# Kernel optimization log

Hardware: AMD Instinct MI355X
Metric: run time of the kernel (lower is better)

## Reference

```python
"""Two layers of a hybrid decoder trunk with three parallel, gated token-mixer branches.

Per layer (sandwich-normalised single mixer sub-layer, then a per-layer input embedding):
  h = RMSNorm_pre(x)
  one combined input projection h @ w_in, columns partitioned into
    A: chunked causal gMLP spatial gating     (u, v, SiLU gate path)
    B: sliding-window GQA with attention sinks (q, k, v, SiLU gate path), partial rotary
    C: chunkwise-parallel mLSTM                (q, k, v, input gate, forget gate, output gate, SiLU gate path)
    merge gates: one D_MODEL-wide sigmoid gate per branch
  each branch output * silu(gate path) -> own projection to D_MODEL -> gated sum -> w_out
  x = x + RMSNorm_post(.)
  x = x + sigmoid(x @ ple_gate) * RMSNorm(p[i] @ ple_proj)

Inputs: x (BATCH, SEQ, D_MODEL) f32, p (DEPTH, BATCH, SEQ, 256) f32, positions (BATCH, SEQ) int32,
per-layer parameters stacked on a leading DEPTH axis. Output: (BATCH, SEQ, D_MODEL).
"""
import jax, jax.numpy as jnp
from jax import lax

D_MODEL = 4096
BATCH = 4
SEQ = 2048
DEPTH = 2

PLE_DIM = 256
N_BRANCHES = 3
BRANCH_WIDTH = D_MODEL // 2
GMLP_CHUNK = 128
GMLP_GROUPS = 8
SWA_HEAD_DIM = 64
SWA_Q_HEADS = BRANCH_WIDTH // SWA_HEAD_DIM
SWA_KV_HEADS = 4
SWA_WINDOW = 128
SWA_BLOCK = 128
ROT_DIM = SWA_HEAD_DIM // 4
ROPE_THETA = 500000.0
MLSTM_HEADS = 4
MLSTM_V_DIM = BRANCH_WIDTH // MLSTM_HEADS
MLSTM_QK_DIM = MLSTM_V_DIM // 2
MLSTM_CHUNK = 64
GATE_SOFTCAP = 15.0
NORM_EPS = 1e-6
NEG_INF = -1e30

SPLIT_SIZES = (
    BRANCH_WIDTH, BRANCH_WIDTH, BRANCH_WIDTH,
    SWA_Q_HEADS * SWA_HEAD_DIM, SWA_KV_HEADS * SWA_HEAD_DIM,
    SWA_KV_HEADS * SWA_HEAD_DIM, BRANCH_WIDTH,
    MLSTM_HEADS * MLSTM_QK_DIM, MLSTM_HEADS * MLSTM_QK_DIM,
    MLSTM_HEADS * MLSTM_V_DIM, MLSTM_HEADS, MLSTM_HEADS,
    BRANCH_WIDTH, BRANCH_WIDTH,
    N_BRANCHES * D_MODEL,
)
N_IN = sum(SPLIT_SIZES)


def rms_norm(x, g):
    xf = x.astype(jnp.float32)
    y = xf * lax.rsqrt(jnp.mean(xf * xf, axis=-1, keepdims=True) + NORM_EPS)
    return (y * g.astype(jnp.float32)).astype(x.dtype)


def layer_norm(x, g, b):
    xf = x.astype(jnp.float32)
    mu = jnp.mean(xf, axis=-1, keepdims=True)
    var = jnp.mean(jnp.square(xf - mu), axis=-1, keepdims=True)
    y = (xf - mu) * lax.rsqrt(var + NORM_EPS)
    return (y * g.astype(jnp.float32) + b.astype(jnp.float32)).astype(x.dtype)


def softcap(z):
    return GATE_SOFTCAP * jnp.tanh(z / GATE_SOFTCAP)


def apply_partial_rope(t, cos, sin):
    half = ROT_DIM // 2
    t1 = t[..., :half].astype(jnp.float32)
    t2 = t[..., half:ROT_DIM].astype(jnp.float32)
    rot = jnp.concatenate([t1 * cos - t2 * sin, t2 * cos + t1 * sin], axis=-1).astype(t.dtype)
    return jnp.concatenate([rot, t[..., ROT_DIM:]], axis=-1)


def gmlp_branch(u, v, ln_g, ln_b, ws, bs):
    B, S, W = v.shape
    nc = S // GMLP_CHUNK
    u = jax.nn.gelu(u, approximate=False)
    v = layer_norm(jax.nn.gelu(v, approximate=False), ln_g, ln_b)
    vg = v.reshape(B, nc, GMLP_CHUNK, GMLP_GROUPS, W // GMLP_GROUPS)
    w_causal = jnp.tril(ws)
    mixed = jnp.einsum('gts,bnsgc->bntgc', w_causal, vg) + bs.T[None, None, :, :, None]
    return u * mixed.reshape(B, S, W)


def swa_branch(q, k, v, sinks, cos, sin):
    B, S, _ = q.shape
    G = SWA_Q_HEADS // SWA_KV_HEADS
    nb = S // SWA_BLOCK
    q = apply_partial_rope(q.reshape(B, S, SWA_Q_HEADS, SWA_HEAD_DIM), cos, sin)
    k = apply_partial_rope(k.reshape(B, S, SWA_KV_HEADS, SWA_HEAD_DIM), cos, sin)
    v = v.reshape(B, S, SWA_KV_HEADS, SWA_HEAD_DIM)
    qb = q.reshape(B, nb, SWA_BLOCK, SWA_KV_HEADS, G, SWA_HEAD_DIM)

    def band(t):
        tp = jnp.pad(t, ((0, 0), (SWA_BLOCK, 0), (0, 0), (0, 0)))
        tp = tp.reshape(B, nb + 1, SWA_BLOCK, SWA_KV_HEADS, SWA_HEAD_DIM)
        return jnp.concatenate([tp[:, :-1], tp[:, 1:]], axis=2)

    kb, vb = band(k), band(v)
    s = jnp.einsum('bnqhgd,bnkhd->bnhgqk', qb, kb).astype(jnp.float32) * (SWA_HEAD_DIM ** -0.5)
    qi = jnp.arange(SWA_BLOCK)[:, None]
    kj = jnp.arange(2 * SWA_BLOCK)[None, :]
    diff = qi + SWA_BLOCK - kj
    local = (diff >= 0) & (diff < SWA_WINDOW)
    not_pad = (jnp.arange(nb)[:, None, None] > 0) | (kj >= SWA_BLOCK)[None]
    mask = local[None] & not_pad
    s = jnp.where(mask[None, :, None, None], s, NEG_INF)
    sink = sinks.astype(jnp.float32).reshape(SWA_KV_HEADS, G)[None, None, :, :, None, None]
    sink = jnp.broadcast_to(sink, s.shape[:-1] + (1,))
    probs = jax.nn.softmax(jnp.concatenate([s, sink], axis=-1), axis=-1)[..., :-1]
    o = jnp.einsum('bnhgqk,bnkhd->bnqhgd', probs.astype(v.dtype), vb)
    return o.reshape(B, S, SWA_Q_HEADS * SWA_HEAD_DIM)


def mlstm_chunkwise(q, k, v, ig, lf):
    B, S, H, dk = q.shape
    dv = v.shape[-1]
    L = MLSTM_CHUNK
    nc = S // L

    def to_chunks(t):
        if t.ndim == 4:
            return t.reshape(B, nc, L, H, t.shape[-1]).transpose(1, 0, 3, 2, 4)
        return t.reshape(B, nc, L, H).transpose(1, 0, 3, 2)

    causal = jnp.tril(jnp.ones((L, L), dtype=bool))

    def step(carry, xs):
        C, n, m = carry
        qc, kc, vc, ic, fc = xs
        b = jnp.cumsum(fc, axis=-1)
        log_d = b[..., :, None] - b[..., None, :] + ic[..., None, :]
        log_d = jnp.where(causal, log_d, NEG_INF)
        m_inter = b + m[..., None]
        m_t = jnp.maximum(m_inter, jnp.max(log_d, axis=-1))
        s = jnp.einsum('bhqd,bhkd->bhqk', qc, kc) * jnp.exp(log_d - m_t[..., None])
        a = jnp.exp(m_inter - m_t)
        num = jnp.einsum('bhqk,bhkv->bhqv', s, vc) + a[..., None] * jnp.einsum('bhqd,bhdv->bhqv', qc, C)
        den = jnp.sum(s, axis=-1) + a * jnp.einsum('bhqd,bhd->bhq', qc, n)
        h = num / jnp.maximum(jnp.abs(den), jnp.exp(-m_t))[..., None]
        g = b[..., -1]
        w_log = g[..., None] - b + ic
        m_new = jnp.maximum(g + m, jnp.max(w_log, axis=-1))
        w = jnp.exp(w_log - m_new[..., None])
        decay = jnp.exp(g + m - m_new)
        C = decay[..., None, None] * C + jnp.einsum('bhl,bhld,bhlv->bhdv', w, kc, vc)
        n = decay[..., None] * n + jnp.einsum('bhl,bhld->bhd', w, kc)
        return (C, n, m_new), h

    init = (jnp.zeros((B, H, dk, dv), jnp.float32), jnp.zeros((B, H, dk), jnp.float32),
            jnp.zeros((B, H), jnp.float32))
    _, hs = lax.scan(step, init, (to_chunks(q), to_chunks(k), to_chunks(v), to_chunks(ig), to_chunks(lf)))
    return hs.transpose(1, 0, 3, 2, 4).reshape(B, S, H, dv)


def mlstm_branch(q, k, v, i_pre, f_pre, o_pre, ib, fb, norm_g):
    B, S, _ = q.shape
    qf = q.reshape(B, S, MLSTM_HEADS, MLSTM_QK_DIM).astype(jnp.float32) * (MLSTM_QK_DIM ** -0.5)
    kf = k.reshape(B, S, MLSTM_HEADS, MLSTM_QK_DIM).astype(jnp.float32)
    vf = v.reshape(B, S, MLSTM_HEADS, MLSTM_V_DIM).astype(jnp.float32)
    ig = softcap(i_pre.astype(jnp.float32) + ib.astype(jnp.float32))
    lf = jax.nn.log_sigmoid(softcap(f_pre.astype(jnp.float32) + fb.astype(jnp.float32)))
    h = mlstm_chunkwise(qf, kf, vf, ig, lf)
    h = h * lax.rsqrt(jnp.mean(h * h, axis=-1, keepdims=True) + NORM_EPS)
    h = h.reshape(B, S, MLSTM_HEADS * MLSTM_V_DIM) * norm_g.astype(jnp.float32)
    return h.astype(o_pre.dtype) * jax.nn.sigmoid(o_pre)


def split_columns(proj):
    idx, acc = [], 0
    for sz in SPLIT_SIZES[:-1]:
        acc += sz
        idx.append(acc)
    return jnp.split(proj, idx, axis=-1)


def hybrid_layer(x, p_l, cos, sin, norm_pre, w_in, gmlp_ln_g, gmlp_ln_b, gmlp_ws, gmlp_bs,
                 attn_sinks, mlstm_ib, mlstm_fb, mlstm_norm_g, w_branch, w_out, norm_post,
                 ple_proj, ple_norm, ple_gate):
    B, S, D = x.shape
    h = rms_norm(x, norm_pre)
    proj = jnp.einsum('bsd,dn->bsn', h, w_in)
    (a_u, a_v, a_z, b_q, b_k, b_v, b_z,
     c_q, c_k, c_v, c_i, c_f, c_o, c_z, gates) = split_columns(proj)
    y_a = gmlp_branch(a_u, a_v, gmlp_ln_g, gmlp_ln_b, gmlp_ws, gmlp_bs) * jax.nn.silu(a_z)
    y_b = swa_branch(b_q, b_k, b_v, attn_sinks, cos, sin) * jax.nn.silu(b_z)
    y_c = mlstm_branch(c_q, c_k, c_v, c_i, c_f, c_o, mlstm_ib, mlstm_fb, mlstm_norm_g) * jax.nn.silu(c_z)
    ys = jnp.stack([y_a, y_b, y_c], axis=2)
    br = jnp.einsum('bsjc,jcd->bsjd', ys, w_branch)
    g = jax.nn.sigmoid(gates.reshape(B, S, N_BRANCHES, D))
    mixed = jnp.sum(g * br, axis=2)
    x = x + rms_norm(jnp.einsum('bsd,de->bse', mixed, w_out), norm_post)
    e = rms_norm(jnp.einsum('bsp,pd->bsd', p_l, ple_proj), ple_norm)
    x = x + jax.nn.sigmoid(jnp.einsum('bsd,de->bse', x, ple_gate)) * e
    return x


def setup_inputs(seed: int = 0) -> dict:
    key = jax.random.key(seed)
    ks = jax.random.split(key, 20)

    def nrm(k, shape, scale):
        return jax.random.normal(k, shape, jnp.float32) * scale

    x = nrm(ks[0], (BATCH, SEQ, D_MODEL), 1.0)
    p = nrm(ks[1], (DEPTH, BATCH, SEQ, PLE_DIM), 1.0)
    start = jax.random.randint(ks[2], (BATCH, 1), 0, 4096, dtype=jnp.int32)
    positions = start + jnp.arange(SEQ, dtype=jnp.int32)[None, :]
    norm_pre = 1.0 + nrm(ks[3], (DEPTH, D_MODEL), 0.05)
    w_in = nrm(ks[4], (DEPTH, D_MODEL, N_IN), D_MODEL ** -0.5)
    gmlp_ln_g = 1.0 + nrm(ks[5], (DEPTH, BRANCH_WIDTH), 0.05)
    gmlp_ln_b = nrm(ks[6], (DEPTH, BRANCH_WIDTH), 0.02)
    gmlp_ws = nrm(ks[7], (DEPTH, GMLP_GROUPS, GMLP_CHUNK, GMLP_CHUNK), GMLP_CHUNK ** -0.5)
    gmlp_bs = 1.0 + nrm(ks[8], (DEPTH, GMLP_GROUPS, GMLP_CHUNK), 0.05)
    attn_sinks = nrm(ks[9], (DEPTH, SWA_Q_HEADS), 0.5)
    mlstm_ib = nrm(ks[10], (DEPTH, MLSTM_HEADS), 0.1)
    mlstm_fb = jnp.linspace(3.0, 6.0, MLSTM_HEADS, dtype=jnp.float32)[None, :] + nrm(ks[11], (DEPTH, MLSTM_HEADS), 0.1)
    mlstm_norm_g = 1.0 + nrm(ks[12], (DEPTH, BRANCH_WIDTH), 0.05)
    w_branch = nrm(ks[13], (DEPTH, N_BRANCHES, BRANCH_WIDTH, D_MODEL), BRANCH_WIDTH ** -0.5)
    w_out = nrm(ks[14], (DEPTH, D_MODEL, D_MODEL), D_MODEL ** -0.5)
    norm_post = 1.0 + nrm(ks[15], (DEPTH, D_MODEL), 0.05)
    ple_proj = nrm(ks[16], (DEPTH, PLE_DIM, D_MODEL), PLE_DIM ** -0.5)
    ple_norm = 1.0 + nrm(ks[17], (DEPTH, D_MODEL), 0.05)
    ple_gate = nrm(ks[18], (DEPTH, D_MODEL, D_MODEL), D_MODEL ** -0.5)
    return {'x': x, 'p': p, 'positions': positions, 'norm_pre': norm_pre, 'w_in': w_in,
            'gmlp_ln_g': gmlp_ln_g, 'gmlp_ln_b': gmlp_ln_b, 'gmlp_ws': gmlp_ws, 'gmlp_bs': gmlp_bs,
            'attn_sinks': attn_sinks, 'mlstm_ib': mlstm_ib, 'mlstm_fb': mlstm_fb,
            'mlstm_norm_g': mlstm_norm_g, 'w_branch': w_branch, 'w_out': w_out,
            'norm_post': norm_post, 'ple_proj': ple_proj, 'ple_norm': ple_norm, 'ple_gate': ple_gate}


def reference(x, p, positions, norm_pre, w_in, gmlp_ln_g, gmlp_ln_b, gmlp_ws, gmlp_bs,
              attn_sinks, mlstm_ib, mlstm_fb, mlstm_norm_g, w_branch, w_out, norm_post,
              ple_proj, ple_norm, ple_gate):
    inv_freq = ROPE_THETA ** (-jnp.arange(0, ROT_DIM, 2, dtype=jnp.float32) / ROT_DIM)
    ang = positions.astype(jnp.float32)[..., None] * inv_freq
    cos = jnp.cos(ang)[:, :, None, :]
    sin = jnp.sin(ang)[:, :, None, :]
    for i in range(DEPTH):
        x = hybrid_layer(x, p[i], cos, sin, norm_pre[i], w_in[i], gmlp_ln_g[i], gmlp_ln_b[i],
                         gmlp_ws[i], gmlp_bs[i], attn_sinks[i], mlstm_ib[i], mlstm_fb[i],
                         mlstm_norm_g[i], w_branch[i], w_out[i], norm_post[i],
                         ple_proj[i], ple_norm[i], ple_gate[i])
    return x
```

## Files before the change

kernel.hip:

```cpp
#include <hip/hip_runtime.h>
#include <cstdio>
#include <cstdint>

#define LAS __attribute__((address_space(3)))
#define GAS __attribute__((address_space(1)))
typedef unsigned short bf16_t;
typedef short bf16x8 __attribute__((ext_vector_type(8)));
typedef float f32x4 __attribute__((ext_vector_type(4)));
typedef float f32x2 __attribute__((ext_vector_type(2)));
typedef unsigned u32x4 __attribute__((ext_vector_type(4)));
typedef unsigned u32x2 __attribute__((ext_vector_type(2)));

typedef GAS float gfloat; typedef GAS bf16_t gbf16; typedef GAS int gint; typedef GAS char gchar; typedef GAS unsigned char guchar; typedef GAS unsigned gunsigned;
typedef GAS f32x4 gf32x4; typedef GAS f32x2 gf32x2; typedef GAS u32x4 gu32x4; typedef GAS u32x2 gu32x2;
constexpr int M_ROWS = 8192, SEQ = 2048, DM = 4096, BW = 2048, NLAYER = 2;
constexpr int N_IN = 31240, IF_COL = 14848;
constexpr int NT_IN = 123;
constexpr int N_IN_T = NT_IN * 256;
constexpr float NORM_EPS = 1e-6f;

__device__ __forceinline__ unsigned cvt_pk_bf16(float lo, float hi) { unsigned r; asm("v_cvt_pk_bf16_f32 %0, %1, %2" : "=v"(r) : "v"(lo), "v"(hi)); return r; }
__device__ __forceinline__ float bf_lo(unsigned w) { return __uint_as_float(w << 16); }
__device__ __forceinline__ float bf_hi(unsigned w) { return __uint_as_float(w & 0xffff0000u); }
__device__ __forceinline__ float bf1(bf16_t b) { return __uint_as_float(((unsigned)b) << 16); }
__device__ __forceinline__ float fsigmoid(float x) { return __builtin_amdgcn_rcpf(1.0f + __expf(-x)); }
__device__ __forceinline__ float wave_sum(float v) {
#pragma unroll
    for (int o = 1; o < 64; o <<= 1) v += __shfl_xor(v, o);
    return v;
}
__device__ __forceinline__ f32x2 gelu_pk(f32x2 v) {
    const f32x2 av = __builtin_elementwise_abs(v), d = av * 0.2316418882f + 1.0f;
    f32x2 t; t.x = __builtin_amdgcn_rcpf(d.x); t.y = __builtin_amdgcn_rcpf(d.y);
    f32x2 q = t * 0.5307027145f + (-0.7265760135f); q = q * t + 0.7107068705f; q = q * t + (-0.142248368f); q = q * t + 0.127414796f; q = q * t;
    const f32x2 s = (v * v) * (-0.72134752044f);
    f32x2 e; e.x = __builtin_amdgcn_exp2f(s.x); e.y = __builtin_amdgcn_exp2f(s.y);
    const f32x2 m = v * (q * e), r = v - m;
    f32x2 o; o.x = v.x < 0.f ? m.x : r.x; o.y = v.y < 0.f ? m.y : r.y; return o;
}
#define LAUNDER_V(x) asm volatile("" : "+v"(x))
#define LAUNDER_S(x) asm volatile("" : "+s"(x))
#define LDS_WAIT() asm volatile("s_waitcnt lgkmcnt(0)" ::: "memory")
#define VM_WAIT() asm volatile("s_waitcnt vmcnt(0)" ::: "memory")
#define MFMA16(a, b, c) __builtin_amdgcn_mfma_f32_16x16x32_bf16((a), (b), (c), 0, 0, 0)

#define XB_TMO      128
#define XB_XCNT(j)  (256  + 64 * (j))
#define XB_XSUB(j)  (1280 + 64 * (j))
#define XB_XGEN(j)  (2304 + 64 * (j))
#define XB_TOP      3328
#define XB_TOPGEN   3392
#define XCD_BAR_WORDS 3456
#define XB_SPIN_CAP (1u << 18)
__device__ __forceinline__ unsigned xb_ld(unsigned* p)              { return __hip_atomic_load(p, __ATOMIC_RELAXED, __HIP_MEMORY_SCOPE_AGENT); }
__device__ __forceinline__ unsigned xb_add(unsigned* p, unsigned v) { return __hip_atomic_fetch_add(p, v, __ATOMIC_RELAXED, __HIP_MEMORY_SCOPE_AGENT); }
__device__ __forceinline__ unsigned xb_xcc_id() { return (unsigned)__builtin_amdgcn_s_getreg((3 << 11) | 20) & 0xFu; }
#define XB_SPIN(cond, bar) do { unsigned _sp = 0; while (cond) { __builtin_amdgcn_s_sleep(1); \
    if ((++_sp & 255u) == 0u) { if (xb_ld(&(bar)[XB_TMO])) break; if (_sp > XB_SPIN_CAP) { atomicAdd(&(bar)[XB_TMO], 1u); break; } } } } while (0)
struct XcdBarrier { unsigned* bar; unsigned x; volatile LAS unsigned* st; };
__device__ __forceinline__ XcdBarrier xcd_barrier_post(unsigned* bar, volatile LAS unsigned* st) {
    XcdBarrier b; b.bar = bar; b.x = xb_xcc_id(); b.st = st;
    if (threadIdx.x == 0) (void)xb_add(&bar[XB_XCNT(b.x)], 1u);
    return b;
}
__device__ __forceinline__ void xcd_barrier_complete(unsigned* bar, unsigned x, unsigned& nloc, unsigned& nx) {
    const unsigned G = gridDim.x * gridDim.y * gridDim.z;
    unsigned sum, cnt, mine, sp = 0u;
    for (;;) {
        sum = 0u; cnt = 0u; mine = 0u;
#pragma unroll
        for (unsigned j = 0; j < 16; ++j) { const unsigned c = xb_ld(&bar[XB_XCNT(j)]); sum += c; cnt += (c > 0u) ? 1u : 0u; mine = (j == x) ? c : mine; }
        if (sum == G) break;
        __builtin_amdgcn_s_sleep(1);
        if ((++sp & 255u) == 0u) { if (xb_ld(&bar[XB_TMO])) break; if (sp > XB_SPIN_CAP) { atomicAdd(&bar[XB_TMO], 1u); break; } }
    }
    nloc = mine > 0u ? mine : 1u; nx = cnt > 0u ? cnt : 1u;
}
__device__ __forceinline__ void xcd_barrier(const XcdBarrier& b) {
    asm volatile("s_waitcnt vmcnt(0)" ::: "memory");
    __syncthreads();
    if (threadIdx.x == 0) {
        unsigned* bar = b.bar;
        __builtin_amdgcn_s_waitcnt(0);
        unsigned nloc = b.st[0], nx = b.st[1];
        if (nloc == 0u) { xcd_barrier_complete(bar, b.x, nloc, nx); b.st[0] = nloc; b.st[1] = nx; }
        const unsigned old = xb_add(&bar[XB_XSUB(b.x)], 1u);
        const unsigned gen = old / nloc;
        if (old + 1u == (gen + 1u) * nloc) {
            __builtin_amdgcn_fence(__ATOMIC_RELEASE, "agent");
            asm volatile("s_waitcnt vmcnt(0)" ::: "memory");
            const unsigned og = xb_add(&bar[XB_TOP], 1u);
            const unsigned tg = og / nx;
            if (og + 1u == (tg + 1u) * nx) xb_add(&bar[XB_TOPGEN], 1u);
            else XB_SPIN(xb_ld(&bar[XB_TOPGEN]) == tg, bar);
            __builtin_amdgcn_fence(__ATOMIC_ACQUIRE, "agent");
            xb_add(&bar[XB_XGEN(b.x)], 1u);
            asm volatile("s_waitcnt vmcnt(0)" ::: "memory");
        } else {
            XB_SPIN(xb_ld(&bar[XB_XGEN(b.x)]) == gen, bar);
            __builtin_amdgcn_fence(__ATOMIC_ACQUIRE, "agent");
            asm volatile("s_waitcnt vmcnt(0)" ::: "memory");
        }
    }
    __syncthreads();
}
#define EPIIN_NS 0
#define EPI_NS16 0
#define EPI_NS32 0

namespace pg8 {
constexpr int BM = 256, BK = 64, HALF = 128, HTB = HALF * BK * 2, STAGE_BYTES = 8 * HTB, NXCD = 8, WGM = 8;
__host__ __device__ __forceinline__ int lds_byte(int r, int c) { const int st = (r >> 4) * 2 + (c >> 5), rr = r & 15, cc = c & 31, ob = rr * 64 + cc * 2; return st * 1024 + (ob ^ (((ob >> 9) & 1) << 5)); }
__host__ __device__ __forceinline__ void stage_rc(int b, int& R, int& C) { const int st = b / 1024, sb = b % 1024, swz = sb ^ (((sb >> 9) & 1) << 5); R = (st >> 1) * 16 + swz / 64; C = (st & 1) * 32 + (swz % 64) / 2; }
__host__ __device__ __forceinline__ int perm32(int rho) { const int n = rho >> 4, i = rho & 15; return 8 * (i >> 2) + 4 * n + (i & 3); }

struct Unit { int pm, pn, seg; };

struct TileOrder {
    int nM, nN, nwg, G, c;
    __device__ __forceinline__ void init(int nM_, int nN_, int G_, int c_) { nM = nM_; nN = nN_; nwg = nM * nN; G = G_; c = c_; }
    __device__ __forceinline__ bool tile(int i, int& pm, int& pn) const {
        const long L = (long)i * G + c; if (L >= nwg) return false;
        int wgid = (int)L; { const int q = nwg / NXCD, r = nwg % NXCD, xcd = wgid % NXCD, off = wgid / NXCD; wgid = (xcd < r ? xcd * (q + 1) : r * (q + 1) + (xcd - r) * q) + off; }
        const int nig = WGM * nN, gid = wgid / nig, fm = gid * WGM, gsz = (nM - fm) < WGM ? (nM - fm) : WGM;
        pm = fm + ((wgid % nig) % gsz); pn = (wgid % nig) / gsz; return true;
    }
};
struct SchedPlain {
    TileOrder T; const gchar* A; const gchar* B; size_t astep, bstep;
    __device__ __forceinline__ bool next(int i, Unit& u) const { u.seg = 0; return T.tile(i, u.pm, u.pn); }
    __device__ __forceinline__ const gchar* a_ptr(const Unit& u) const { return A + (size_t)u.pm * astep; }
    __device__ __forceinline__ const gchar* b_ptr(const Unit& u) const { return B + (size_t)u.pn * bstep; }
};
struct SchedBranch {
    TileOrder T; const gchar* A; const gchar* B; size_t astep, bstep, aseg, bseg;
    __device__ __forceinline__ bool next(int i, Unit& u) const { const int t = i / 3; u.seg = i - 3 * t; return T.tile(t, u.pm, u.pn); }
    __device__ __forceinline__ const gchar* a_ptr(const Unit& u) const { return A + (size_t)u.seg * aseg + (size_t)u.pm * astep; }
    __device__ __forceinline__ const gchar* b_ptr(const Unit& u) const { return B + (size_t)u.seg * bseg + (size_t)u.pn * bstep; }
};

template <class Epi, class Sched>
__device__ __forceinline__ void gemm_phase(LAS unsigned char* lds, const int K, const int lda, const int ldb, const Sched& S, const Epi& E) {
    int tid = threadIdx.x; LAUNDER_V(tid);
    const int wid = __builtin_amdgcn_readfirstlane(tid >> 6), lane = tid & 63, wr = wid >> 2, wc = wid & 3, fr = lane & 15, fq = lane >> 4;
    const int nt = K / BK;
    unsigned voffA, voffB;
    { int R, C; stage_rc(tid * 16, R, C); const int Rb = Epi::PERM ? ((R & ~31) + perm32(R & 31)) : R;
      voffA = (unsigned)(R * lda + C) * 2u; voffB = (unsigned)(Rb * ldb + C) * 2u; }
    const unsigned qstepA = 64u * (unsigned)lda * 2u, qstepB = 64u * (unsigned)ldb * 2u;
    const size_t kstep = (size_t)(BK * 2);
    const size_t hstepA = (size_t)HALF * lda * 2, hstepB = (size_t)HALF * ldb * 2;
    const unsigned ldsw = (unsigned)wid * 1024u;
    const int aoff = lds_byte(wr * 64 + fr, fq * 8), boff = lds_byte(wc * 32 + fr, fq * 8);
#define PG8_SA(b, h) (((b) * 2 + (h)) * HTB)
#define PG8_SB(b, h) ((4 + (b) * 2 + (h)) * HTB)
#define PG8_STAGE(bufoff, gbase, voff) do { _Pragma("unroll") for (int _i = 0; _i < 2; ++_i) \
        __builtin_amdgcn_global_load_lds((const gunsigned*)((const gchar*)(gbase) + (size_t)_i * q##voff + (voff)), (LAS unsigned*)(lds + (bufoff) + ldsw + _i * 8192), 16, 0, 0); } while (0)
#define qvoffA qstepA
#define qvoffB qstepB
#define PG8_LDA(dst, b, h) do { _Pragma("unroll") for (int m = 0; m < 4; ++m) _Pragma("unroll") for (int k = 0; k < 2; ++k) dst[m][k] = *(const LAS bf16x8*)(lds + PG8_SA(b, h) + aoff + m * 2048 + k * 1024); } while (0)
#define PG8_LDB(dst, b, h) do { _Pragma("unroll") for (int n = 0; n < 2; ++n) _Pragma("unroll") for (int k = 0; k < 2; ++k) dst[n][k] = *(const LAS bf16x8*)(lds + PG8_SB(b, h) + boff + n * 2048 + k * 1024); } while (0)
#define PG8_MMA(ai, bj, At, Bt) do { __builtin_amdgcn_s_setprio(1); _Pragma("unroll") for (int m = 0; m < 4; ++m) _Pragma("unroll") for (int n = 0; n < 2; ++n) _Pragma("unroll") for (int k = 0; k < 2; ++k) \
        acc[ai][bj][m][n] = __builtin_amdgcn_mfma_f32_16x16x32_bf16(Bt[n][k], At[m][k], acc[ai][bj][m][n], 0, 0, 0); __builtin_amdgcn_s_setprio(0); } while (0)
#define PG8_WAIT_V(n) asm volatile("s_waitcnt vmcnt(" #n ")" ::: "memory")
#define PG8_WAIT_VR() do { if constexpr (Epi::NS == 16) asm volatile("s_waitcnt vmcnt(24)" ::: "memory"); else if constexpr (Epi::NS == 32) asm volatile("s_waitcnt vmcnt(40)" ::: "memory"); else asm volatile("s_waitcnt vmcnt(8)" ::: "memory"); } while (0)
#define PG8_WAIT_L(n) asm volatile("s_waitcnt lgkmcnt(" #n ")" ::: "memory")
#define PG8_BAR __builtin_amdgcn_s_barrier()
#define PG8_SCHED __builtin_amdgcn_sched_barrier(0)
    Unit cur, nxt; int ui = 0; bool relax_next = false;
    if (!S.next(0, cur)) return;
    f32x4 acc[2][2][4][2];
#pragma unroll
    for (int a = 0; a < 2; ++a)
#pragma unroll
        for (int b = 0; b < 2; ++b)
#pragma unroll
            for (int m = 0; m < 4; ++m)
#pragma unroll
                for (int n = 0; n < 2; ++n) acc[a][b][m][n] = (f32x4){0.f, 0.f, 0.f, 0.f};
    bf16x8 At[4][2], B0[2][2], B1[2][2];
    const gchar* cA = S.a_ptr(cur); const gchar* cB = S.b_ptr(cur);
    PG8_STAGE(PG8_SB(0, 0), cB, voffB); PG8_STAGE(PG8_SB(0, 1), cB + hstepB, voffB); PG8_STAGE(PG8_SA(0, 0), cA, voffA); PG8_STAGE(PG8_SA(0, 1), cA + hstepA, voffA);
    if (wr == 1) PG8_BAR;
    PG8_WAIT_V(2); PG8_BAR;
    PG8_STAGE(PG8_SB(1, 0), cB + kstep, voffB); PG8_STAGE(PG8_SA(1, 0), cA + kstep, voffA); PG8_STAGE(PG8_SB(1, 1), cB + hstepB + kstep, voffB);
    PG8_WAIT_V(6); PG8_BAR;
    for (;;) {
        const bool has_next = S.next(ui + 1, nxt);
        const gchar* nA = has_next ? S.a_ptr(nxt) : cA; const gchar* nB = has_next ? S.b_ptr(nxt) : cB;
        for (int t = 0; t < nt; t += 2) {
            const bool last = (t == nt - 2); const bool relax = Epi::NS > 0 && (t == 0) && relax_next;
            const gchar* a1 = cA + (size_t)(t + 1) * kstep;
            const gchar* a2 = last ? nA : cA + (size_t)(t + 2) * kstep; const gchar* b2 = last ? nB : cB + (size_t)(t + 2) * kstep;
            const gchar* a3 = a2 + kstep; const gchar* b3 = b2 + kstep;
            PG8_LDB(B0, 0, 0); PG8_LDB(B1, 0, 1); PG8_SCHED; PG8_LDA(At, 0, 0); PG8_STAGE(PG8_SA(1, 1), a1 + hstepA, voffA);
            if (relax) PG8_WAIT_VR(); else PG8_WAIT_V(8); PG8_WAIT_L(0); PG8_BAR; PG8_MMA(0, 0, At, B0); PG8_MMA(0, 1, At, B1); PG8_BAR; PG8_SCHED;
            PG8_LDA(At, 0, 1); PG8_STAGE(PG8_SB(0, 0), b2, voffB); PG8_STAGE(PG8_SB(0, 1), b2 + hstepB, voffB); PG8_STAGE(PG8_SA(0, 0), a2, voffA);
            if (relax) PG8_WAIT_VR(); else PG8_WAIT_V(8); PG8_WAIT_L(0); PG8_BAR; PG8_MMA(1, 0, At, B0); PG8_MMA(1, 1, At, B1); PG8_BAR; PG8_SCHED;
            PG8_LDB(B0, 1, 0); PG8_LDB(B1, 1, 1); PG8_SCHED; PG8_LDA(At, 1, 0); PG8_STAGE(PG8_SA(0, 1), a2 + hstepA, voffA);
            PG8_WAIT_V(8); PG8_WAIT_L(0); PG8_BAR; PG8_MMA(0, 0, At, B0); PG8_MMA(0, 1, At, B1); PG8_BAR; PG8_SCHED;
            PG8_LDA(At, 1, 1); PG8_STAGE(PG8_SB(1, 0), b3, voffB); PG8_STAGE(PG8_SB(1, 1), b3 + hstepB, voffB); PG8_STAGE(PG8_SA(1, 0), a3, voffA);
            PG8_WAIT_V(8); PG8_WAIT_L(0); PG8_BAR; PG8_MMA(1, 0, At, B0); PG8_MMA(1, 1, At, B1); PG8_BAR; PG8_SCHED;
        }
        if (wr == 0) PG8_BAR;
        { const int ln_ = (int)__builtin_amdgcn_mbcnt_hi(~0u, __builtin_amdgcn_mbcnt_lo(~0u, 0u)); E(acc, cur, wr, wc, ln_ & 15, ln_ >> 4); } relax_next = E.relax(cur);
        if (!has_next) break;
        if (!E.keep(cur)) {
#pragma unroll
            for (int a = 0; a < 2; ++a)
#pragma unroll
                for (int b = 0; b < 2; ++b)
#pragma unroll
                    for (int m = 0; m < 4; ++m)
#pragma unroll
                        for (int n = 0; n < 2; ++n) acc[a][b][m][n] = (f32x4){0.f, 0.f, 0.f, 0.f};
        }
        cur = nxt; cA = nA; cB = nB; ++ui;
        if (wr == 1) PG8_BAR;
    }
    PG8_WAIT_V(0);
    PG8_BAR;
#undef PG8_SA
#undef PG8_SB
#undef PG8_STAGE
#undef qvoffA
#undef qvoffB
#undef PG8_LDA
#undef PG8_LDB
#undef PG8_MMA
#undef PG8_WAIT_V
#undef PG8_WAIT_VR
#undef PG8_WAIT_L
#undef PG8_BAR
#undef PG8_SCHED
}
}

constexpr size_t MiB = 1u << 20;
constexpr size_t WS_CTL = 0, CTL_ZERO_BYTES = 1 * MiB;
constexpr int CW_BAR = 4096;
constexpr size_t CTL_SSQ1 = 256 * 1024;
constexpr size_t SZ_WIN = (size_t)N_IN_T * DM * 2, SZ_WBR = (size_t)3 * DM * BW * 2, SZ_WSQ = (size_t)DM * DM * 2, SZ_WPP = (size_t)DM * 256 * 2;
constexpr size_t WS_WIN = 2 * MiB;
constexpr size_t WS_WBR = WS_WIN + 2 * SZ_WIN;
constexpr size_t WS_WOUT = WS_WBR + 2 * SZ_WBR;
constexpr size_t WS_WPG = WS_WOUT + 2 * SZ_WSQ;
constexpr size_t WS_WPP = WS_WPG + 2 * SZ_WSQ;
constexpr size_t SZ_ROWS_BW = (size_t)M_ROWS * BW * 2, SZ_ROWS_D = (size_t)M_ROWS * DM * 2;
constexpr size_t WS_XB = WS_WPP + 2 * SZ_WPP;
constexpr size_t WS_PB = WS_XB + SZ_ROWS_D;
constexpr size_t WS_CS = WS_PB + (size_t)2 * M_ROWS * 256 * 2;
constexpr size_t WS_SSQ0 = WS_CS + (size_t)M_ROWS * 16 * 4;
constexpr size_t WS_AU = WS_SSQ0 + (size_t)M_ROWS * 4;
constexpr size_t WS_AV = WS_AU + SZ_ROWS_BW, WS_AZ = WS_AV + SZ_ROWS_BW, WS_BQ = WS_AZ + SZ_ROWS_BW;
constexpr size_t WS_BK = WS_BQ + SZ_ROWS_BW;
constexpr size_t WS_BV = WS_BK + (size_t)M_ROWS * 256 * 2;
constexpr size_t WS_BZ = WS_BV + (size_t)M_ROWS * 256 * 2;
constexpr size_t WS_CQ = WS_BZ + SZ_ROWS_BW;
constexpr size_t WS_CK = WS_CQ + (size_t)M_ROWS * 1024 * 2;
constexpr size_t WS_CV = WS_CK + (size_t)M_ROWS * 1024 * 2;
constexpr size_t WS_CO = WS_CV + SZ_ROWS_BW, WS_CZ = WS_CO + SZ_ROWS_BW;
constexpr size_t WS_G = WS_CZ + SZ_ROWS_BW;
constexpr size_t WS_IF = WS_G + (size_t)M_ROWS * 12288 * 2;
constexpr size_t WS_LNP = WS_IF + (size_t)M_ROWS * 8 * 4;
constexpr size_t WS_YA = WS_LNP + (size_t)M_ROWS * 32 * 8;
constexpr size_t WS_NUM = WS_YA + 3 * SZ_ROWS_BW;
constexpr size_t WS_SSQC = WS_NUM + SZ_ROWS_BW;
constexpr size_t WS_DN = WS_SSQC + (size_t)M_ROWS * 64 * 4;
constexpr size_t WS_MIX = WS_DN + (size_t)M_ROWS * 4 * 4;
constexpr size_t WS_OUT = WS_MIX + SZ_ROWS_D;
constexpr size_t WS_OUTP = WS_OUT + SZ_ROWS_D;
constexpr size_t WS_ERAW = WS_OUTP + (size_t)M_ROWS * 64 * 4;
constexpr size_t WS_ERP = WS_ERAW + SZ_ROWS_D;
constexpr size_t WS_RSO = WS_ERP + (size_t)M_ROWS * 64 * 4;
constexpr size_t WS_RSE = WS_RSO + (size_t)M_ROWS * 4;
constexpr size_t WS_X1B = WS_RSE + (size_t)M_ROWS * 4;
constexpr size_t WS_END = WS_X1B + SZ_ROWS_D;
static_assert(WS_WIN % 256 == 0 && WS_XB % 256 == 0 && WS_AU % 256 == 0 && WS_G % 256 == 0 && WS_YA % 256 == 0 && WS_MIX % 256 == 0 && WS_X1B % 256 == 0, "alignment");

#ifndef EPIIN_NT
#define EPIIN_NT 0
#endif
#if EPIIN_NT
#define EPIIN_STORE(v, p) __builtin_nontemporal_store((v), (p))
#else
#define EPIIN_STORE(v, p) (*(p) = (v))
#endif
#ifndef EPI_NS16
#define EPI_NS16 16
#endif
#ifndef EPI_NS32
#define EPI_NS32 32
#endif
#ifndef EPIIN_NS
#define EPIIN_NS 16
#endif
namespace pg8 {
struct EpiIn {
    static constexpr bool PERM = true; static constexpr int NS = EPIIN_NS;
    __device__ __forceinline__ bool relax(const Unit& u) const { return u.pn < 122; }
    const gfloat* ssq; guchar* ws;
    __device__ __forceinline__ bool keep(const Unit&) const { return false; }
    __device__ __forceinline__ void operator()(f32x4 (&acc)[2][2][4][2], const Unit& u, int wr, int wc, int fr, int fq) const {
        const int pn = u.pn; const int row0 = u.pm * BM + wr * 64 + fr;
        size_t off; int ldc, t0, act; float sc = 1.f;
        if (pn < 8)        { off = WS_AU; ldc = 2048; t0 = 0; act = 1; }
        else if (pn < 16)  { off = WS_AV; ldc = 2048; t0 = 8; act = 5; }
        else if (pn < 24)  { off = WS_AZ; ldc = 2048; t0 = 16; act = 2; }
        else if (pn < 32)  { off = WS_BQ; ldc = 2048; t0 = 24; act = 0; }
        else if (pn < 33)  { off = WS_BK; ldc = 256; t0 = 32; act = 0; }
        else if (pn < 34)  { off = WS_BV; ldc = 256; t0 = 33; act = 0; }
        else if (pn < 42)  { off = WS_BZ; ldc = 2048; t0 = 34; act = 2; }
        else if (pn < 46)  { off = WS_CQ; ldc = 1024; t0 = 42; act = 0; sc = 0.0625f; }
        else if (pn < 50)  { off = WS_CK; ldc = 1024; t0 = 46; act = 0; }
        else if (pn < 58)  { off = WS_CV; ldc = 2048; t0 = 50; act = 0; }
        else if (pn < 66)  { off = WS_CO; ldc = 2048; t0 = 58; act = 3; }
        else if (pn < 74)  { off = WS_CZ; ldc = 2048; t0 = 66; act = 2; }
        else if (pn < 122) { off = WS_G; ldc = 12288; t0 = 74; act = 3; }
        else               { off = WS_IF; ldc = 8; t0 = 122; act = 4; }
        const int col0 = (pn - t0) * BM + wc * 32 + 8 * fq;
        if (act == 4) {
            if (wc == 0 && fq == 0) {
                gfloat* dst = (gfloat*)(ws + off);
#pragma unroll
                for (int ai = 0; ai < 2; ++ai)
#pragma unroll
                    for (int m = 0; m < 4; ++m) { const int row = row0 + ai * HALF + m * 16; const float rs = rsqrtf(ssq[row] * (1.0f / DM) + NORM_EPS);
                        *(gf32x4*)(dst + (size_t)row * 8) = acc[ai][0][m][0] * rs; *(gf32x4*)(dst + (size_t)row * 8 + 4) = acc[ai][0][m][1] * rs; }
            }
            return;
        }
        gbf16* base = (gbf16*)(ws + off);
#pragma unroll
        for (int ai = 0; ai < 2; ++ai)
#pragma unroll
            for (int m = 0; m < 4; ++m) {
                const int row = row0 + ai * HALF + m * 16; const float rs = rsqrtf(ssq[row] * (1.0f / DM) + NORM_EPS) * sc;
                gbf16* rowp = base + (size_t)row * ldc + col0; float ls = 0.f, lq = 0.f;
#pragma unroll
                for (int bj = 0; bj < 2; ++bj) {
                    f32x4 v0 = acc[ai][bj][m][0] * rs, v1 = acc[ai][bj][m][1] * rs;
                    if (act == 1 || act == 5) {
                        f32x2 a = gelu_pk((f32x2){v0[0], v0[1]}), b = gelu_pk((f32x2){v0[2], v0[3]}), c = gelu_pk((f32x2){v1[0], v1[1]}), d = gelu_pk((f32x2){v1[2], v1[3]});
                        v0 = (f32x4){a.x, a.y, b.x, b.y}; v1 = (f32x4){c.x, c.y, d.x, d.y};
                        if (act == 5) { ls += (v0[0] + v0[1]) + (v0[2] + v0[3]) + (v1[0] + v1[1]) + (v1[2] + v1[3]);
                            lq += (v0[0] * v0[0] + v0[1] * v0[1]) + (v0[2] * v0[2] + v0[3] * v0[3]) + (v1[0] * v1[0] + v1[1] * v1[1]) + (v1[2] * v1[2] + v1[3] * v1[3]); }
                    } else if (act == 2) {
#pragma unroll
                        for (int j = 0; j < 4; ++j) { v0[j] = v0[j] * fsigmoid(v0[j]); v1[j] = v1[j] * fsigmoid(v1[j]); }
                    } else if (act == 3) {
#pragma unroll
                        for (int j = 0; j < 4; ++j) { v0[j] = fsigmoid(v0[j]); v1[j] = fsigmoid(v1[j]); }
                    }
                    u32x4 w; w.x = cvt_pk_bf16(v0[0], v0[1]); w.y = cvt_pk_bf16(v0[2], v0[3]); w.z = cvt_pk_bf16(v1[0], v1[1]); w.w = cvt_pk_bf16(v1[2], v1[3]);
                    EPIIN_STORE(w, (gu32x4*)(rowp + bj * HALF));
                }
                if (act == 5) {
                    ls += __shfl_xor(ls, 16); ls += __shfl_xor(ls, 32); lq += __shfl_xor(lq, 16); lq += __shfl_xor(lq, 32);
                    if (fq == 0) *(gf32x2*)(ws + WS_LNP + ((size_t)row * 32 + (pn - 8) * 4 + wc) * 8) = (f32x2){ls, lq};
                }
            }
    }
};
struct EpiBranch {
    static constexpr bool PERM = true; static constexpr int NS = EPI_NS16;
    __device__ __forceinline__ bool relax(const Unit& u) const { return u.seg == 2; }
    const gbf16* G; gbf16* MIX;
    __device__ __forceinline__ bool keep(const Unit& u) const { return u.seg != 2; }
    __device__ __forceinline__ void operator()(f32x4 (&acc)[2][2][4][2], const Unit& u, int wr, int wc, int fr, int fq) const {
        const int row0 = u.pm * BM + wr * 64 + fr, col0 = u.pn * BM + wc * 32 + 8 * fq; const int seg = u.seg;
#pragma unroll
        for (int ai = 0; ai < 2; ++ai)
#pragma unroll
            for (int m = 0; m < 4; ++m) {
                const int row = row0 + ai * HALF + m * 16; const gbf16* gp = G + (size_t)row * 12288 + seg * DM + col0;
#pragma unroll
                for (int bj = 0; bj < 2; ++bj) {
                    const u32x4 ga = *(const gu32x4*)(gp + bj * HALF);
                    float f[8] = {bf_lo(ga.x), bf_hi(ga.x), bf_lo(ga.y), bf_hi(ga.y), bf_lo(ga.z), bf_hi(ga.z), bf_lo(ga.w), bf_hi(ga.w)};
#pragma unroll
                    for (int j = 0; j < 8; ++j) f[j] = fmaxf(f[j], 1e-20f);
                    if (seg != 2) {
                        const u32x4 gb = *(const gu32x4*)(gp + DM + bj * HALF);
                        const float h[8] = {bf_lo(gb.x), bf_hi(gb.x), bf_lo(gb.y), bf_hi(gb.y), bf_lo(gb.z), bf_hi(gb.z), bf_lo(gb.w), bf_hi(gb.w)};
#pragma unroll
                        for (int j = 0; j < 8; ++j) f[j] = f[j] * __builtin_amdgcn_rcpf(fmaxf(h[j], 1e-20f));
                    }
                    f32x4 v0 = acc[ai][bj][m][0], v1 = acc[ai][bj][m][1];
                    v0 = v0 * (f32x4){f[0], f[1], f[2], f[3]}; v1 = v1 * (f32x4){f[4], f[5], f[6], f[7]};
                    if (seg != 2) { acc[ai][bj][m][0] = v0; acc[ai][bj][m][1] = v1; }
                    else { u32x4 w; w.x = cvt_pk_bf16(v0[0], v0[1]); w.y = cvt_pk_bf16(v0[2], v0[3]); w.z = cvt_pk_bf16(v1[0], v1[1]); w.w = cvt_pk_bf16(v1[2], v1[3]);
                        *(gu32x4*)(MIX + (size_t)row * DM + col0 + bj * HALF) = w; }
                }
                if (m == 3) asm volatile("" ::: "memory");
            }
    }
};
struct EpiSq {
    static constexpr bool PERM = true; static constexpr int NS = EPI_NS16;
    __device__ __forceinline__ bool relax(const Unit&) const { return true; }
    gbf16* O; gfloat* P;
    __device__ __forceinline__ bool keep(const Unit&) const { return false; }
    __device__ __forceinline__ void operator()(f32x4 (&acc)[2][2][4][2], const Unit& u, int wr, int wc, int fr, int fq) const {
        const int row0 = u.pm * BM + wr * 64 + fr, col0 = u.pn * BM + wc * 32 + 8 * fq;
#pragma unroll
        for (int ai = 0; ai < 2; ++ai)
#pragma unroll
            for (int m = 0; m < 4; ++m) {
                const int row = row0 + ai * HALF + m * 16; float q = 0.f;
#pragma unroll
                for (int bj = 0; bj < 2; ++bj) {
                    const f32x4 v0 = acc[ai][bj][m][0], v1 = acc[ai][bj][m][1];
                    q += (v0[0] * v0[0] + v0[1] * v0[1]) + (v0[2] * v0[2] + v0[3] * v0[3]) + (v1[0] * v1[0] + v1[1] * v1[1]) + (v1[2] * v1[2] + v1[3] * v1[3]);
                    u32x4 w; w.x = cvt_pk_bf16(v0[0], v0[1]); w.y = cvt_pk_bf16(v0[2], v0[3]); w.z = cvt_pk_bf16(v1[0], v1[1]); w.w = cvt_pk_bf16(v1[2], v1[3]);
                    if (O) *(gu32x4*)(O + (size_t)row * DM + col0 + bj * HALF) = w; else asm volatile("" :: "v"(w));
                }
                q += __shfl_xor(q, 16); q += __shfl_xor(q, 32);
                if (fq == 0) P[(size_t)row * 64 + u.pn * 4 + wc] = q;
            }
    }
};
struct EpiPle {
    static constexpr bool PERM = false; static constexpr int NS = EPI_NS32;
    __device__ __forceinline__ bool relax(const Unit&) const { return true; }
    const gfloat* XIN; gfloat* XOUT; gbf16* XB; const gbf16* OUT; const gbf16* ERAW; const gfloat* RSO; const gfloat* RSE; const gfloat* npost; const gfloat* pnorm; gfloat* SSQN; int last;
    __device__ __forceinline__ bool keep(const Unit&) const { return false; }
    __device__ __forceinline__ void operator()(f32x4 (&acc)[2][2][4][2], const Unit& u, int wr, int wc, int fr, int fq) const {
        const int row0 = u.pm * BM + wr * 64 + fr, col0 = u.pn * BM + wc * 32 + 4 * fq;
#pragma unroll
        for (int ai = 0; ai < 2; ++ai)
#pragma unroll
            for (int m = 0; m < 4; ++m) {
                const int row = row0 + ai * HALF + m * 16; const float rso = RSO[row], rse = RSE[row]; float q = 0.f; const size_t ro = (size_t)row * DM;
#pragma unroll
                for (int bj = 0; bj < 2; ++bj)
#pragma unroll
                    for (int n = 0; n < 2; ++n) {
                        const int col = col0 + bj * HALF + n * 16;
                        const f32x4 x = *(const gf32x4*)(XIN + ro + col); const u32x2 ob = *(const gu32x2*)(OUT + ro + col), eb = *(const gu32x2*)(ERAW + ro + col);
                        const f32x4 np = *(const gf32x4*)(npost + col), pn = *(const gf32x4*)(pnorm + col);
                        const f32x4 o = {bf_lo(ob.x), bf_hi(ob.x), bf_lo(ob.y), bf_hi(ob.y)}, e = {bf_lo(eb.x), bf_hi(eb.x), bf_lo(eb.y), bf_hi(eb.y)};
                        const f32x4 a = acc[ai][bj][m][n]; f32x4 r;
#pragma unroll
                        for (int j = 0; j < 4; ++j) { const float x1 = x[j] + o[j] * rso * np[j]; r[j] = x1 + fsigmoid(a[j]) * (e[j] * rse * pn[j]); q += r[j] * r[j]; }
                        *(gf32x4*)(XOUT + ro + col) = r;
                        if (!last) { u32x2 w; w.x = cvt_pk_bf16(r[0], r[1]); w.y = cvt_pk_bf16(r[2], r[3]); *(gu32x2*)(XB + ro + col) = w; }
                    }
                if (!last) { q += __shfl_xor(q, 16); q += __shfl_xor(q, 32); if (fq == 0) (void)__hip_atomic_fetch_add(SSQN + row, q, __ATOMIC_RELAXED, __HIP_MEMORY_SCOPE_AGENT); }
                if (m & 1) asm volatile("" ::: "memory");
            }
    }
};
}

constexpr int LDS_BYTES = 147456;
constexpr int MISC_OFF = LDS_BYTES - 128;
constexpr int ARGS_OFF = LDS_BYTES - 512;
constexpr int NWAVES = 8, NTHREADS = 512;

struct Ctx {
    LAS unsigned char* lds; int tid, lane, wave, vcu, G, bx;
};

struct TrTile { const gfloat* W; const gfloat* kscale; gbf16* WT; int ldw, K; };
constexpr int TR_PER_LAYER = 7808 + 1536 + 1024 + 1024 + 64;
__device__ __forceinline__ TrTile tr_decode(int it, const gfloat* w_in, const gfloat* norm_pre, const gfloat* w_branch, const gfloat* w_out, const gfloat* ple_gate, const gfloat* ple_proj, guchar* ws) {
    const int l = it / TR_PER_LAYER; int r = it - l * TR_PER_LAYER; TrTile t; int kt, ntile;
    if (r < 7808) { kt = r / 244; ntile = r - kt * 244; const int src = ntile < 116 ? ntile * 128 : ntile * 128 + 8;
        t.ldw = N_IN; t.K = DM; t.W = w_in + (size_t)l * DM * N_IN + (size_t)kt * 128 * N_IN + src; t.kscale = norm_pre + l * DM + kt * 128;
        t.WT = (gbf16*)(ws + WS_WIN + (size_t)l * SZ_WIN) + (size_t)ntile * 128 * DM + kt * 128; return t; }
    r -= 7808; t.kscale = nullptr; t.ldw = DM;
    if (r < 1536) { const int j = r / 512; const int rr = r - j * 512; kt = rr / 32; ntile = rr - kt * 32; t.K = BW;
        t.W = w_branch + ((size_t)(l * 3 + j) * BW + (size_t)kt * 128) * DM + ntile * 128;
        t.WT = (gbf16*)(ws + WS_WBR + (size_t)l * SZ_WBR) + (size_t)j * DM * BW + (size_t)ntile * 128 * BW + kt * 128; return t; }
    r -= 1536;
    if (r < 2048) { const int which = r / 1024; const int rr = r - which * 1024; kt = rr / 32; ntile = rr - kt * 32; t.K = DM;
        t.W = (which ? ple_gate : w_out) + ((size_t)l * DM + (size_t)kt * 128) * DM + ntile * 128;
        t.WT = (gbf16*)(ws + (which ? WS_WPG : WS_WOUT) + (size_t)l * SZ_WSQ) + (size_t)ntile * 128 * DM + kt * 128; return t; }
    r -= 2048; kt = r / 32; ntile = r - kt * 32; t.K = 256;
    t.W = ple_proj + ((size_t)l * 256 + (size_t)kt * 128) * DM + ntile * 128;
    t.WT = (gbf16*)(ws + WS_WPP + (size_t)l * SZ_WPP) + (size_t)ntile * 128 * 256 + kt * 128; return t;
}
__device__ __forceinline__ void tr_run(const Ctx& F, int it0, int it1, int sk0, int sk1, int me, int nw, const gfloat* w_in, const gfloat* norm_pre, const gfloat* w_branch,
                                       const gfloat* w_out, const gfloat* ple_gate, const gfloat* ple_proj, guchar* ws) {
    int tid = F.tid; LAUNDER_V(tid);
    {
        constexpr int RS = 264; const int NIT = it1 - it0 - (sk1 - sk0);
        const int c4 = tid & 31, kr = tid >> 5, kc = tid & 15;
        f32x4 va[8], vb[8]; float ka[8], kb[8]; TrTile ta, tb;
#define TR_LOAD(T_, V_, K_, IT_) do { T_ = tr_decode(it0 + (IT_) + (((it0 + (IT_)) >= sk0) ? (sk1 - sk0) : 0), w_in, norm_pre, w_branch, w_out, ple_gate, ple_proj, ws); \
        _Pragma("unroll") for (int i = 0; i < 8; ++i) { V_[i] = *(const gf32x4*)(T_.W + (size_t)(i * 16 + kr) * T_.ldw + 4 * c4); K_[i] = T_.kscale ? T_.kscale[i * 16 + kr] : 1.0f; } } while (0)
#define TR_PUT(V_, K_) do { _Pragma("unroll") for (int i = 0; i < 8; ++i) { const f32x4 a = V_[i] * K_[i]; u32x2 w; w.x = cvt_pk_bf16(a[0], a[1]); w.y = cvt_pk_bf16(a[2], a[3]); \
        *(LAS u32x2*)(F.lds + (i * 16 + kr) * RS + c4 * 8) = w; } } while (0)
#define TR_GET(WT_, K_) do { _Pragma("unroll") for (int q = 0; q < 4; ++q) { const int n = 32 * q + (tid >> 4); const LAS bf16_t* s = (const LAS bf16_t*)(F.lds + (8 * kc) * RS + 2 * n); unsigned e[8]; \
        _Pragma("unroll") for (int j = 0; j < 8; ++j) e[j] = s[j * (RS / 2)]; \
        u32x4 o; o.x = e[0] | (e[1] << 16); o.y = e[2] | (e[3] << 16); o.z = e[4] | (e[5] << 16); o.w = e[6] | (e[7] << 16); \
        *(gu32x4*)(WT_ + (size_t)n * K_ + 8 * kc) = o; } } while (0)
        int it = me;
        if (it < NIT) TR_LOAD(ta, va, ka, it);
        if (it + nw < NIT) TR_LOAD(tb, vb, kb, it + nw);
        while (it < NIT) {
            { TR_PUT(va, ka); __syncthreads(); gbf16* wt = ta.WT; const int kk = ta.K;
              if (it + 2 * nw < NIT) TR_LOAD(ta, va, ka, it + 2 * nw);
              TR_GET(wt, kk); __syncthreads(); }
            it += nw; if (it >= NIT) break;
            { TR_PUT(vb, kb); __syncthreads(); gbf16* wt = tb.WT; const int kk = tb.K;
              if (it + 2 * nw < NIT) TR_LOAD(tb, vb, kb, it + 2 * nw);
              TR_GET(wt, kk); __syncthreads(); }
            it += nw;
        }
#undef TR_LOAD
#undef TR_PUT
#undef TR_GET
    }
}
constexpr int TR_DEFER0 = TR_PER_LAYER + 7808 + 1536, TR_DEFER1 = TR_DEFER0 + 2048;
__device__ __forceinline__ void p0_prologue(const Ctx& F, const gfloat* x, const gfloat* p, const gint* positions, const gfloat* norm_pre, const gfloat* w_in, const gfloat* w_branch,
                                            const gfloat* w_out, const gfloat* ple_gate, const gfloat* ple_proj, guchar* ws) {
    int tid = F.tid; LAUNDER_V(tid);
    tr_run(F, 0, NLAYER * TR_PER_LAYER, TR_DEFER0, TR_DEFER1, F.vcu, F.G, w_in, norm_pre, w_branch, w_out, ple_gate, ple_proj, ws);
    const int gt = F.vcu * NTHREADS + tid, NGT = F.G * NTHREADS;
    for (int i = gt; i < NLAYER * 256 * DM; i += NGT) { const int l = i / (256 * DM), rr = (i / DM) & 255, k = i & (DM - 1);
        float val = 0.f; if (rr < 8) val = w_in[(size_t)l * DM * N_IN + (size_t)k * N_IN + IF_COL + rr] * norm_pre[l * DM + k];
        ((gbf16*)(ws + WS_WIN + (size_t)l * SZ_WIN))[(size_t)(122 * 256 + rr) * DM + k] = (bf16_t)(cvt_pk_bf16(val, 0.f) & 0xffffu); }
    for (int i = gt; i < NLAYER * M_ROWS * 256 / 4; i += NGT) { const f32x4 a = ((const gf32x4*)p)[i]; u32x2 w; w.x = cvt_pk_bf16(a[0], a[1]); w.y = cvt_pk_bf16(a[2], a[3]); ((gu32x2*)(ws + WS_PB))[i] = w; }
    for (int i = gt; i < M_ROWS * 8; i += NGT) { const int row = i >> 3, j = i & 7; const float inv = powf(500000.0f, -(float)j * 0.125f); const float ang = (float)positions[row] * inv;
        gfloat* cs = (gfloat*)(ws + WS_CS) + (size_t)row * 16; cs[j] = cosf(ang); cs[8 + j] = sinf(ang); }
    { const int gw = F.vcu * NWAVES + F.wave, NGW = F.G * NWAVES;
      for (int m = gw; m < M_ROWS; m += NGW) { const gf32x4* xr = (const gf32x4*)(x + (size_t)m * DM) + F.lane; gu32x2* o = (gu32x2*)(ws + WS_XB + (size_t)m * DM * 2) + F.lane; float s = 0.f;
#pragma unroll
          for (int j = 0; j < 16; ++j) { const f32x4 a = xr[64 * j]; s += (a[0] * a[0] + a[1] * a[1]) + (a[2] * a[2] + a[3] * a[3]); u32x2 w; w.x = cvt_pk_bf16(a[0], a[1]); w.y = cvt_pk_bf16(a[2], a[3]); o[64 * j] = w; }
          s = wave_sum(s); if (F.lane == 0) ((gfloat*)(ws + WS_SSQ0))[m] = s; } }
}

__device__ __forceinline__ u32x2 pack4(const f32x4 v) { u32x2 w; w.x = cvt_pk_bf16(v[0], v[1]); w.y = cvt_pk_bf16(v[2], v[3]); return w; }
__device__ __forceinline__ bf16x8 mk_frag(const u32x2 lo, const u32x2 hi) { const u32x4 t = {lo.x, lo.y, hi.x, hi.y}; return __builtin_bit_cast(bf16x8, t); }
__device__ __forceinline__ bf16x8 frag_const(unsigned w) { const u32x4 t = {w, w, w, w}; return __builtin_bit_cast(bf16x8, t); }

constexpr int GM_WL = 0, GM_VT = 34816, GM_ST = 104448, GM_RS = 272;
__device__ __forceinline__ void gmlp_unit(const Ctx& F, int b, int n, int g, guchar* ws, const gfloat* ln_g, const gfloat* ln_b, const gfloat* wsp, const gfloat* bsp) {
    int tid = F.tid; LAUNDER_V(tid); const int lane = tid & 63, w = F.wave, r16 = lane & 15, q4 = lane >> 4;
    const int row0 = b * SEQ + n * 128, c0 = g * 256;
    const gbf16* AU = (const gbf16*)(ws + WS_AU); const gbf16* AV = (const gbf16*)(ws + WS_AV); const gbf16* AZ = (const gbf16*)(ws + WS_AZ); gbf16* YA = (gbf16*)(ws + WS_YA);
    if (tid < 128) { const gf32x2* pp = (const gf32x2*)(ws + WS_LNP) + (size_t)(row0 + tid) * 32; float s = 0.f, q = 0.f;
#pragma unroll 8
        for (int j = 0; j < 32; ++j) { const f32x2 t = pp[j]; s += t.x; q += t.y; }
        const float mu = s * (1.0f / BW); const float var = fmaxf(q * (1.0f / BW) - mu * mu, 0.f);
        *(LAS f32x2*)(F.lds + GM_ST + tid * 8) = (f32x2){mu, rsqrtf(var + NORM_EPS)}; }
#pragma unroll
    for (int k = 0; k < 8; ++k) { const int item = tid + 512 * k, t = item >> 5, ch = item & 31;
        f32x4 a = *(const gf32x4*)(wsp + ((size_t)(g * 128 + t)) * 128 + 4 * ch);
#pragma unroll
        for (int e = 0; e < 4; ++e) if (4 * ch + e > t) a[e] = 0.f;
        *(LAS u32x2*)(F.lds + GM_WL + t * GM_RS + ch * 8) = pack4(a); }
    __syncthreads();
#pragma unroll
    for (int k = 0; k < 8; ++k) { const int item = tid + 512 * k, s = item & 127, ch = item >> 7;
        const u32x4 raw = *(const gu32x4*)(AV + (size_t)(row0 + s) * BW + c0 + 8 * ch);
        const f32x4 g0 = *(const gf32x4*)(ln_g + c0 + 8 * ch), g1 = *(const gf32x4*)(ln_g + c0 + 8 * ch + 4), b0 = *(const gf32x4*)(ln_b + c0 + 8 * ch), b1 = *(const gf32x4*)(ln_b + c0 + 8 * ch + 4);
        const f32x2 st = *(const LAS f32x2*)(F.lds + GM_ST + s * 8);
        const float xv[8] = {bf_lo(raw.x), bf_hi(raw.x), bf_lo(raw.y), bf_hi(raw.y), bf_lo(raw.z), bf_hi(raw.z), bf_lo(raw.w), bf_hi(raw.w)};
        const float gg[8] = {g0[0], g0[1], g0[2], g0[3], g1[0], g1[1], g1[2], g1[3]}, bb[8] = {b0[0], b0[1], b0[2], b0[3], b1[0], b1[1], b1[2], b1[3]};
#pragma unroll
        for (int i = 0; i < 8; ++i) { const float y = (xv[i] - st.x) * st.y * gg[i] + bb[i];
            *(LAS bf16_t*)(F.lds + GM_VT + (8 * ch + i) * GM_RS + 2 * s) = (bf16_t)(cvt_pk_bf16(y, 0.f) & 0xffffu); } }
    __syncthreads();
    f32x4 acc[2][8];
#pragma unroll
    for (int m = 0; m < 2; ++m)
#pragma unroll
        for (int n8 = 0; n8 < 8; ++n8) acc[m][n8] = (f32x4){0.f, 0.f, 0.f, 0.f};
    bf16x8 af[2][4];
#pragma unroll
    for (int m = 0; m < 2; ++m)
#pragma unroll
        for (int ks = 0; ks < 4; ++ks) af[m][ks] = *(const LAS bf16x8*)(F.lds + GM_VT + (32 * w + 16 * m + r16) * GM_RS + ks * 64 + q4 * 16);
#pragma unroll
    for (int n8 = 0; n8 < 8; ++n8)
#pragma unroll
        for (int ks = 0; ks < 4; ++ks) if (ks <= n8 / 2) {
            const bf16x8 bfr = *(const LAS bf16x8*)(F.lds + GM_WL + (16 * n8 + r16) * GM_RS + ks * 64 + q4 * 16);
#pragma unroll
            for (int m = 0; m < 2; ++m) acc[m][n8] = MFMA16(af[m][ks], bfr, acc[m][n8]); }
#pragma unroll
    for (int n8 = 0; n8 < 8; ++n8) { const int t = 16 * n8 + r16; const float bsv = bsp[g * 128 + t]; const size_t ro = (size_t)(row0 + t) * BW + c0 + 32 * w + 4 * q4;
#pragma unroll
        for (int m = 0; m < 2; ++m) { const u32x2 ub = *(const gu32x2*)(AU + ro + 16 * m), zb = *(const gu32x2*)(AZ + ro + 16 * m);
            const f32x4 a = acc[m][n8] + bsv; f32x4 y;
            y[0] = a[0] * bf_lo(ub.x) * bf_lo(zb.x); y[1] = a[1] * bf_hi(ub.x) * bf_hi(zb.x); y[2] = a[2] * bf_lo(ub.y) * bf_lo(zb.y); y[3] = a[3] * bf_hi(ub.y) * bf_hi(zb.y);
            *(gu32x2*)(YA + ro + 16 * m) = pack4(y); } }
    __syncthreads();
}

constexpr int SW_KL = 0, SW_VT = 36864, SW_QL = 70656, SW_RS = 144, SW_VS = 528;
__device__ __forceinline__ void rope8(const u32x4 a, const u32x4 bq, const gfloat* cs, float scale, u32x4& o1, u32x4& o2) {
    const f32x4 c0 = *(const gf32x4*)cs, c1 = *(const gf32x4*)(cs + 4), s0 = *(const gf32x4*)(cs + 8), s1 = *(const gf32x4*)(cs + 12);
    const float t1[8] = {bf_lo(a.x), bf_hi(a.x), bf_lo(a.y), bf_hi(a.y), bf_lo(a.z), bf_hi(a.z), bf_lo(a.w), bf_hi(a.w)};
    const float t2[8] = {bf_lo(bq.x), bf_hi(bq.x), bf_lo(bq.y), bf_hi(bq.y), bf_lo(bq.z), bf_hi(bq.z), bf_lo(bq.w), bf_hi(bq.w)};
    const float cc[8] = {c0[0], c0[1], c0[2], c0[3], c1[0], c1[1], c1[2], c1[3]}, ss[8] = {s0[0], s0[1], s0[2], s0[3], s1[0], s1[1], s1[2], s1[3]};
    float r1[8], r2[8];
#pragma unroll
    for (int i = 0; i < 8; ++i) { r1[i] = (t1[i] * cc[i] - t2[i] * ss[i]) * scale; r2[i] = (t2[i] * cc[i] + t1[i] * ss[i]) * scale; }
    o1 = (u32x4){cvt_pk_bf16(r1[0], r1[1]), cvt_pk_bf16(r1[2], r1[3]), cvt_pk_bf16(r1[4], r1[5]), cvt_pk_bf16(r1[6], r1[7])};
    o2 = (u32x4){cvt_pk_bf16(r2[0], r2[1]), cvt_pk_bf16(r2[2], r2[3]), cvt_pk_bf16(r2[4], r2[5]), cvt_pk_bf16(r2[6], r2[7])};
}
__device__ __forceinline__ u32x4 scale8(const u32x4 a, float sc) {
    return (u32x4){cvt_pk_bf16(bf_lo(a.x) * sc, bf_hi(a.x) * sc), cvt_pk_bf16(bf_lo(a.y) * sc, bf_hi(a.y) * sc), cvt_pk_bf16(bf_lo(a.z) * sc, bf_hi(a.z) * sc), cvt_pk_bf16(bf_lo(a.w) * sc, bf_hi(a.w) * sc)};
}
__device__ __forceinline__ void swa_unit(const Ctx& F, int b, int n, int hk, guchar* ws, const gfloat* sinks) {
    int tid = F.tid; LAUNDER_V(tid); const int lane = tid & 63, w = F.wave, r16 = lane & 15, q4 = lane >> 4;
    const int r0 = b * SEQ + n * 128, kr0 = r0 - 128;
    const gbf16* BQ = (const gbf16*)(ws + WS_BQ); const gbf16* BK = (const gbf16*)(ws + WS_BK); const gbf16* BV = (const gbf16*)(ws + WS_BV); const gbf16* BZ = (const gbf16*)(ws + WS_BZ);
    gbf16* YB = (gbf16*)(ws + WS_YA) + (size_t)M_ROWS * BW; const gfloat* CS = (const gfloat*)(ws + WS_CS);
#pragma unroll
    for (int k = 0; k < 4; ++k) { const int item = tid + 512 * k, key = item >> 3, ch = item & 7; const bool pad = (n == 0 && key < 128);
        if (ch == 1) continue;
        const gbf16* src = BK + (size_t)(kr0 + key) * 256 + hk * 64;
        LAS unsigned char* dst = F.lds + SW_KL + key * SW_RS;
        if (pad) { *(LAS u32x4*)(dst + ch * 16) = (u32x4){0u, 0u, 0u, 0u}; if (ch == 0) *(LAS u32x4*)(dst + 16) = (u32x4){0u, 0u, 0u, 0u}; }
        else if (ch == 0) { u32x4 o1, o2; rope8(*(const gu32x4*)src, *(const gu32x4*)(src + 8), CS + (size_t)(kr0 + key) * 16, 1.0f, o1, o2); *(LAS u32x4*)dst = o1; *(LAS u32x4*)(dst + 16) = o2; }
        else *(LAS u32x4*)(dst + ch * 16) = *(const gu32x4*)(src + 8 * ch); }
#pragma unroll
    for (int k = 0; k < 4; ++k) { const int item = tid + 512 * k, key = item & 255, ch = item >> 8; const bool pad = (n == 0 && key < 128);
        u32x4 raw = {0u, 0u, 0u, 0u}; if (!pad) raw = *(const gu32x4*)(BV + (size_t)(kr0 + key) * 256 + hk * 64 + 8 * ch);
        const unsigned e[4] = {raw.x, raw.y, raw.z, raw.w};
#pragma unroll
        for (int i = 0; i < 8; ++i) *(LAS bf16_t*)(F.lds + SW_VT + (8 * ch + i) * SW_VS + 2 * key) = (bf16_t)((e[i >> 1] >> ((i & 1) * 16)) & 0xffffu); }
    for (int hi = 0; hi < 8; ++hi) {
        const int hq = hk * 8 + hi;
#pragma unroll
        for (int k = 0; k < 2; ++k) { const int item = tid + 512 * k, qr = item >> 3, ch = item & 7;
            if (ch == 1) continue;
            const gbf16* src = BQ + (size_t)(r0 + qr) * BW + hq * 64; LAS unsigned char* dst = F.lds + SW_QL + qr * SW_RS;
            if (ch == 0) { u32x4 o1, o2; rope8(*(const gu32x4*)src, *(const gu32x4*)(src + 8), CS + (size_t)(r0 + qr) * 16, 0.125f, o1, o2); *(LAS u32x4*)dst = o1; *(LAS u32x4*)(dst + 16) = o2; }
            else *(LAS u32x4*)(dst + ch * 16) = scale8(*(const gu32x4*)(src + 8 * ch), 0.125f); }
        __syncthreads();
        bf16x8 bq[2];
#pragma unroll
        for (int ks = 0; ks < 2; ++ks) bq[ks] = *(const LAS bf16x8*)(F.lds + SW_QL + (16 * w + r16) * SW_RS + ks * 64 + q4 * 16);
        f32x4 s[16];
#pragma unroll
        for (int kt = 0; kt < 16; ++kt) { s[kt] = (f32x4){0.f, 0.f, 0.f, 0.f};
#pragma unroll
            for (int ks = 0; ks < 2; ++ks) { const bf16x8 a = *(const LAS bf16x8*)(F.lds + SW_KL + (16 * kt + r16) * SW_RS + ks * 64 + q4 * 16); s[kt] = MFMA16(a, bq[ks], s[kt]); } }
        const int qi = 16 * w + r16; const float sink = sinks[hq]; float mx = sink;
#pragma unroll
        for (int kt = 0; kt < 16; ++kt)
#pragma unroll
            for (int e = 0; e < 4; ++e) { const int kj = 16 * kt + 4 * q4 + e; const bool valid = (kj > qi) && (kj <= qi + 128) && (n > 0 || kj >= 128);
                s[kt][e] = valid ? s[kt][e] : -1e30f; mx = fmaxf(mx, s[kt][e]); }
        mx = fmaxf(mx, __shfl_xor(mx, 16)); mx = fmaxf(mx, __shfl_xor(mx, 32));
        float sum = 0.f;
#pragma unroll
        for (int kt = 0; kt < 16; ++kt)
#pragma unroll
            for (int e = 0; e < 4; ++e) { const float pv = (s[kt][e] > -1e29f) ? __expf(s[kt][e] - mx) : 0.f; s[kt][e] = pv; sum += pv; }
        sum += __shfl_xor(sum, 16); sum += __shfl_xor(sum, 32); sum += __expf(sink - mx);
        const float inv = 1.0f / sum;
        f32x4 o[4];
#pragma unroll
        for (int dt = 0; dt < 4; ++dt) o[dt] = (f32x4){0.f, 0.f, 0.f, 0.f};
#pragma unroll
        for (int kk = 0; kk < 8; ++kk) { const bf16x8 pf = mk_frag(pack4(s[2 * kk]), pack4(s[2 * kk + 1]));
#pragma unroll
            for (int dt = 0; dt < 4; ++dt) { const LAS unsigned char* vp = F.lds + SW_VT + (16 * dt + r16) * SW_VS + (32 * kk + 4 * q4) * 2;
                const bf16x8 a = mk_frag(*(const LAS u32x2*)vp, *(const LAS u32x2*)(vp + 32)); o[dt] = MFMA16(a, pf, o[dt]); } }
        const size_t ro = (size_t)(r0 + qi) * BW + hq * 64 + 4 * q4;
#pragma unroll
        for (int dt = 0; dt < 4; ++dt) { const u32x2 zb = *(const gu32x2*)(BZ + ro + 16 * dt); f32x4 y;
            y[0] = o[dt][0] * inv * bf_lo(zb.x); y[1] = o[dt][1] * inv * bf_hi(zb.x); y[2] = o[dt][2] * inv * bf_lo(zb.y); y[3] = o[dt][3] * inv * bf_hi(zb.y);
            *(gu32x2*)(YB + ro + 16 * dt) = pack4(y); }
        __syncthreads();
    }
}

#ifndef ML_R1A
#define ML_R1A 1
#endif
#ifndef ML_R1B
#define ML_R1B 1
#endif
#ifndef ML_RWR
#define ML_RWR 1
#endif
constexpr int ML_QL = 0, ML_KA = 33792, ML_KB = 67584, ML_VT = 101376, ML_VW = 105984, ML_VW2 = 110736, ML_CT = 115488, ML_X = 132912, ML_GATE = 142128, ML_GSZ = 1344, ML_RS = 528, ML_TS = 144;
static_assert(ML_GATE + 2 * ML_GSZ <= ARGS_OFF, "mLSTM LDS map");
typedef short s16x4 __attribute__((ext_vector_type(4)));
__device__ __forceinline__ bf16x8 tr_frag8(const LAS unsigned char* img, int rs, int row0, int col0, int r16) {
    const LAS unsigned char* p0 = img + (row0 + (r16 >> 2)) * rs + (col0 + 4 * (r16 & 3)) * 2;
    const s16x4 a = __builtin_amdgcn_ds_read_tr16_b64_v4i16((LAS s16x4*)p0);
    const s16x4 b = __builtin_amdgcn_ds_read_tr16_b64_v4i16((LAS s16x4*)(p0 + 4 * rs));
    return __builtin_shufflevector(a, b, 0, 1, 2, 3, 4, 5, 6, 7);
}
__device__ __forceinline__ float dpp_shr(float v, float ident, int n) {
    const int r = n == 1 ? __builtin_amdgcn_update_dpp(__float_as_int(ident), __float_as_int(v), 0x111, 0xf, 0xf, false)
                : n == 2 ? __builtin_amdgcn_update_dpp(__float_as_int(ident), __float_as_int(v), 0x112, 0xf, 0xf, false)
                : n == 4 ? __builtin_amdgcn_update_dpp(__float_as_int(ident), __float_as_int(v), 0x114, 0xf, 0xf, false)
                         : __builtin_amdgcn_update_dpp(__float_as_int(ident), __float_as_int(v), 0x118, 0xf, 0xf, false);
    return __int_as_float(r);
}
__device__ __forceinline__ float wave_scan_add(float v, int lane) {
    v += dpp_shr(v, 0.f, 1); v += dpp_shr(v, 0.f, 2); v += dpp_shr(v, 0.f, 4); v += dpp_shr(v, 0.f, 8);
    const float t0 = __int_as_float(__builtin_amdgcn_readlane(__float_as_int(v), 15)), t1 = __int_as_float(__builtin_amdgcn_readlane(__float_as_int(v), 31)), t2 = __int_as_float(__builtin_amdgcn_readlane(__float_as_int(v), 47));
    const int row = lane >> 4; const float add = row == 0 ? 0.f : (row == 1 ? t0 : (row == 2 ? t0 + t1 : (t0 + t1) + t2));
    return v + add;
}
__device__ __forceinline__ float wave_scan_max(float v, int lane) {
    const float NI = -3.0e38f;
    v = fmaxf(v, dpp_shr(v, NI, 1)); v = fmaxf(v, dpp_shr(v, NI, 2)); v = fmaxf(v, dpp_shr(v, NI, 4)); v = fmaxf(v, dpp_shr(v, NI, 8));
    const float t0 = __int_as_float(__builtin_amdgcn_readlane(__float_as_int(v), 15)), t1 = __int_as_float(__builtin_amdgcn_readlane(__float_as_int(v), 31)), t2 = __int_as_float(__builtin_amdgcn_readlane(__float_as_int(v), 47));
    const int row = lane >> 4; const float mx = row == 0 ? NI : (row == 1 ? t0 : (row == 2 ? fmaxf(t0, t1) : fmaxf(fmaxf(t0, t1), t2)));
    return fmaxf(v, mx);
}
__device__ __forceinline__ float softcap15(float z) { const float e = __expf(z * (2.0f / 15.0f)); return 15.0f * (1.0f - 2.0f * __builtin_amdgcn_rcpf(e + 1.0f)); }
__device__ __forceinline__ void mlstm_unit(const Ctx& F, int b, int h, int sl, guchar* ws, const gfloat* ibp, const gfloat* fbp, const gfloat* norm_g) {
    int tid = F.tid; LAUNDER_V(tid); const int lane = tid & 63, w = F.wave, r16 = lane & 15, q4 = lane >> 4;
    const gbf16* CQ = (const gbf16*)(ws + WS_CQ) + h * 256; const gbf16* CK = (const gbf16*)(ws + WS_CK) + h * 256; const gbf16* CV = (const gbf16*)(ws + WS_CV) + h * 512 + sl * 32;
    const gbf16* CO = (const gbf16*)(ws + WS_CO) + h * 512 + sl * 32; const gbf16* CZ = (const gbf16*)(ws + WS_CZ) + h * 512 + sl * 32;
    const gfloat* IFB = (const gfloat*)(ws + WS_IF);
    gbf16* NUM = (gbf16*)(ws + WS_NUM) + h * 512 + sl * 32; gfloat* SSQC = (gfloat*)(ws + WS_SSQC); gfloat* DNB = (gfloat*)(ws + WS_DN);
    const int rowb = b * SEQ;
    const bf16x8 ones = frag_const(0x3f803f80u), zeros = frag_const(0u);
    for (int i = tid; i < 33 * ML_RS / 16; i += NTHREADS) *(LAS u32x4*)(F.lds + ML_CT + i * 16) = (u32x4){0u, 0u, 0u, 0u};
    f32x4 st[2][3];
#pragma unroll
    for (int i = 0; i < 2; ++i)
#pragma unroll
        for (int dt = 0; dt < 3; ++dt) st[i][dt] = (f32x4){0.f, 0.f, 0.f, 0.f};
    float m_prev = 0.f;
    const float ibv = ibp[h], fbv = fbp[h];
    const f32x4 ng0 = *(const gf32x4*)(norm_g + h * 512 + sl * 32 + 4 * q4), ng1 = *(const gf32x4*)(norm_g + h * 512 + sl * 32 + 16 + 4 * q4);
    u32x4 qreg[4], kreg[4], vreg; float gi = 0.f, gf = 0.f;
#define ML_LOAD(c) do { const int rc_ = rowb + (c) * 64; _Pragma("unroll") for (int k_ = 0; k_ < 4; ++k_) { const int it_ = tid + 512 * k_, s_ = it_ >> 5, ch_ = it_ & 31; \
        qreg[k_] = *(const gu32x4*)(CQ + (size_t)(rc_ + s_) * 1024 + 8 * ch_); kreg[k_] = *(const gu32x4*)(CK + (size_t)(rc_ + s_) * 1024 + 8 * ch_); } \
        if (tid < 256) vreg = *(const gu32x4*)(CV + (size_t)(rc_ + (tid >> 2)) * BW + 8 * (tid & 3)); } while (0)
#define ML_GLOAD(c) do { if (w == 7) { const int r_ = rowb + (c) * 64 + lane; gi = IFB[(size_t)r_ * 8 + h]; gf = IFB[(size_t)r_ * 8 + 4 + h]; } } while (0)
#define ML_GPREP(par) do { if (w == 7) { const float ig_ = softcap15(gi + ibv); const float z_ = softcap15(gf + fbv); \
        const float lf_ = -(fmaxf(-z_, 0.f) + log1pf(__expf(-fabsf(z_)))); const float bc_ = wave_scan_add(lf_, lane); const float u_ = ig_ - bc_; const float pm_ = wave_scan_max(u_, lane); \
        const float Mv_ = fmaxf(m_prev, pm_); const float M63_ = __int_as_float(__builtin_amdgcn_readlane(__float_as_int(Mv_), 63)); const float g_ = __int_as_float(__builtin_amdgcn_readlane(__float_as_int(bc_), 63)); \
        LAS float* gp_ = (LAS float*)(F.lds + ML_GATE + (par) * ML_GSZ); gp_[lane] = u_; gp_[64 + lane] = Mv_; gp_[128 + lane] = __expf(m_prev - Mv_); gp_[192 + lane] = __expf(-(bc_ + Mv_)); \
        gp_[256 + lane] = __expf(u_ - M63_); if (lane == 0) gp_[320] = __expf(m_prev - M63_); m_prev = g_ + M63_; } } while (0)
#define ML_WRITE(kb_, vw_, gpn_) do { _Pragma("unroll") for (int k_ = 0; k_ < 4; ++k_) { const int it_ = tid + 512 * k_, s_ = it_ >> 5, ch_ = it_ & 31; \
        *(LAS u32x4*)(F.lds + ML_QL + s_ * ML_RS + ch_ * 16) = qreg[k_]; *(LAS u32x4*)(F.lds + (kb_) + s_ * ML_RS + ch_ * 16) = kreg[k_]; } \
        if (tid < 256) { const int s_ = tid >> 2, ch_ = tid & 3; const unsigned e_[4] = {vreg.x, vreg.y, vreg.z, vreg.w}; const float ws_ = (gpn_)[256 + s_]; \
            _Pragma("unroll") for (int i_ = 0; i_ < 8; ++i_) { const unsigned hv_ = (e_[i_ >> 1] >> ((i_ & 1) * 16)) & 0xffffu; \
                *(LAS bf16_t*)(F.lds + ML_VT + (8 * ch_ + i_) * ML_TS + 2 * s_) = (bf16_t)hv_; \
                *(LAS bf16_t*)(F.lds + (vw_) + (8 * ch_ + i_) * ML_TS + 2 * s_) = (bf16_t)(cvt_pk_bf16(__uint_as_float(hv_ << 16) * ws_, 0.f) & 0xffffu); } \
            if (ch_ == 0) *(LAS bf16_t*)(F.lds + (vw_) + 32 * ML_TS + 2 * s_) = (bf16_t)(cvt_pk_bf16(ws_, 0.f) & 0xffffu); } } while (0)
    ML_LOAD(0); ML_GLOAD(0);
    ML_GPREP(0);
    ML_GLOAD(1);
    __syncthreads();
    ML_WRITE(ML_KA, ML_VW, ((const LAS float*)(F.lds + ML_GATE)));
    __syncthreads();
    for (int c = 0; c < 32; ++c) {
        const int par = c & 1; const LAS float* gp = (const LAS float*)(F.lds + ML_GATE + par * ML_GSZ);
        const int vt = ML_VT, kb = par ? ML_KB : ML_KA, kbn = par ? ML_KA : ML_KB, vw = par ? ML_VW2 : ML_VW, vwn = par ? ML_VW : ML_VW2;
        const LAS float* gpn = (const LAS float*)(F.lds + ML_GATE + (par ^ 1) * ML_GSZ);
        const int rowc = rowb + c * 64;
        if (c + 1 < 32) { ML_LOAD(c + 1); ML_GPREP(par ^ 1); if (c + 2 < 32) ML_GLOAD(c + 2); }
        u32x2 ob0 = {0u, 0u}, ob1 = {0u, 0u}, zb0 = {0u, 0u}, zb1 = {0u, 0u};
        if (w < 4) { const size_t ro = (size_t)(rowc + 16 * w + r16) * BW + 4 * q4;
            ob0 = *(const gu32x2*)(CO + ro); ob1 = *(const gu32x2*)(CO + ro + 16); zb0 = *(const gu32x2*)(CZ + ro); zb1 = *(const gu32x2*)(CZ + ro + 16); }
        f32x4 oacc[3];
        for (int rp_ = 0; rp_ < ML_R1B; ++rp_) {
#pragma unroll
        for (int dt = 0; dt < 3; ++dt) oacc[dt] = (f32x4){0.f, 0.f, 0.f, 0.f};
        if (w < 4) {
            const int T = w;
            bf16x8 bq[8];
#pragma unroll
            for (int ks = 0; ks < 8; ++ks) bq[ks] = *(const LAS bf16x8*)(F.lds + ML_QL + (16 * T + r16) * ML_RS + ks * 64 + q4 * 16);
            f32x4 sa[4];
#pragma unroll
            for (int s4 = 0; s4 < 4; ++s4) { sa[s4] = (f32x4){0.f, 0.f, 0.f, 0.f};
                if (s4 <= T) {
#pragma unroll
                    for (int ks = 0; ks < 8; ++ks) { const bf16x8 a = *(const LAS bf16x8*)(F.lds + kb + (16 * s4 + r16) * ML_RS + ks * 64 + q4 * 16); sa[s4] = MFMA16(a, bq[ks], sa[s4]); } } }
            const int tl = 16 * T + r16; const float Mt = gp[64 + tl];
#pragma unroll
            for (int s4 = 0; s4 < 4; ++s4) { const f32x4 uu = *(const LAS f32x4*)(gp + 16 * s4 + 4 * q4);
#pragma unroll
                for (int e = 0; e < 4; ++e) { const int sl_ = 16 * s4 + 4 * q4 + e; sa[s4][e] = (sl_ <= tl) ? sa[s4][e] * __expf(uu[e] - Mt) : 0.f; } }
#pragma unroll
            for (int kk = 0; kk < 2; ++kk) { const bf16x8 pf = mk_frag(pack4(sa[2 * kk]), pack4(sa[2 * kk + 1]));
#pragma unroll
                for (int dt = 0; dt < 3; ++dt) { bf16x8 a;
                    if (dt < 2) { const LAS unsigned char* vp = F.lds + vt + (16 * dt + r16) * ML_TS + (32 * kk + 4 * q4) * 2; a = mk_frag(*(const LAS u32x2*)vp, *(const LAS u32x2*)(vp + 32)); }
                    else a = (r16 == 0) ? ones : zeros;
                    oacc[dt] = MFMA16(a, pf, oacc[dt]); } }
        } else {
            const int T = w - 4; f32x4 ia[3];
#pragma unroll
            for (int dt = 0; dt < 3; ++dt) ia[dt] = (f32x4){0.f, 0.f, 0.f, 0.f};
#pragma unroll
            for (int ks = 0; ks < 8; ++ks) { const bf16x8 bqv = *(const LAS bf16x8*)(F.lds + ML_QL + (16 * T + r16) * ML_RS + ks * 64 + q4 * 16);
#pragma unroll
                for (int dt = 0; dt < 3; ++dt) { bf16x8 a;
                    if (dt < 2) a = *(const LAS bf16x8*)(F.lds + ML_CT + (16 * dt + r16) * ML_RS + ks * 64 + q4 * 16);
                    else { a = *(const LAS bf16x8*)(F.lds + ML_CT + 32 * ML_RS + ks * 64 + q4 * 16); if (r16 != 0) a = zeros; }
                    ia[dt] = MFMA16(a, bqv, ia[dt]); } }
            const int tl = 16 * T + r16;
            *(LAS f32x4*)(F.lds + ML_X + tl * 144 + (4 * q4) * 4) = ia[0]; *(LAS f32x4*)(F.lds + ML_X + tl * 144 + (16 + 4 * q4) * 4) = ia[1];
            if (q4 == 0) *(LAS f32x4*)(F.lds + ML_X + tl * 144 + 32 * 4) = ia[2];
        }
        }
        __syncthreads();
        if (w < 4) {
            const int tl = 16 * w + r16; const float at = gp[128 + tl], en = gp[192 + tl];
            const f32x4 x0 = *(const LAS f32x4*)(F.lds + ML_X + tl * 144 + (4 * q4) * 4), x1 = *(const LAS f32x4*)(F.lds + ML_X + tl * 144 + (16 + 4 * q4) * 4);
            const float xd = *(const LAS float*)(F.lds + ML_X + tl * 144 + 32 * 4);
            const f32x4 n0 = oacc[0] + x0 * at, n1 = oacc[1] + x1 * at;
            float den = oacc[2][0] + xd * at; den = __shfl(den, r16);
            float sq = (n0[0] * n0[0] + n0[1] * n0[1]) + (n0[2] * n0[2] + n0[3] * n0[3]) + (n1[0] * n1[0] + n1[1] * n1[1]) + (n1[2] * n1[2] + n1[3] * n1[3]);
            sq += __shfl_xor(sq, 16); sq += __shfl_xor(sq, 32);
            const size_t ro = (size_t)(rowc + tl) * BW + 4 * q4;
            f32x4 t0, t1;
            t0[0] = n0[0] * ng0[0] * bf_lo(ob0.x) * bf_lo(zb0.x); t0[1] = n0[1] * ng0[1] * bf_hi(ob0.x) * bf_hi(zb0.x); t0[2] = n0[2] * ng0[2] * bf_lo(ob0.y) * bf_lo(zb0.y); t0[3] = n0[3] * ng0[3] * bf_hi(ob0.y) * bf_hi(zb0.y);
            t1[0] = n1[0] * ng1[0] * bf_lo(ob1.x) * bf_lo(zb1.x); t1[1] = n1[1] * ng1[1] * bf_hi(ob1.x) * bf_hi(zb1.x); t1[2] = n1[2] * ng1[2] * bf_lo(ob1.y) * bf_lo(zb1.y); t1[3] = n1[3] * ng1[3] * bf_hi(ob1.y) * bf_hi(zb1.y);
            *(gu32x2*)(NUM + ro) = pack4(t0); *(gu32x2*)(NUM + ro + 16) = pack4(t1);
            if (q4 == 0) { SSQC[(size_t)(rowc + tl) * 64 + h * 16 + sl] = sq; if (sl == 0) DNB[(size_t)(rowc + tl) * 4 + h] = fmaxf(fabsf(den), en); }
        }
        { const float dec = gp[320];
#pragma unroll
          for (int i = 0; i < 2; ++i)
#pragma unroll
              for (int dt = 0; dt < 3; ++dt) st[i][dt] = st[i][dt] * dec;
#pragma unroll
          for (int kk = 0; kk < 2; ++kk) { bf16x8 a[2], bv[3];
#pragma unroll
              for (int i = 0; i < 2; ++i) a[i] = tr_frag8(F.lds + kb, ML_RS, 32 * kk + 8 * q4, 32 * w + 16 * i, r16);
#pragma unroll
              for (int dt = 0; dt < 2; ++dt) bv[dt] = *(const LAS bf16x8*)(F.lds + vw + (16 * dt + r16) * ML_TS + kk * 64 + q4 * 16);
              bv[2] = *(const LAS bf16x8*)(F.lds + vw + 32 * ML_TS + kk * 64 + q4 * 16); if (r16 != 0) bv[2] = zeros;
#pragma unroll
              for (int i = 0; i < 2; ++i)
#pragma unroll
                  for (int dt = 0; dt < 3; ++dt) st[i][dt] = MFMA16(a[i], bv[dt], st[i][dt]); }
#pragma unroll
          for (int i = 0; i < 2; ++i) {
#pragma unroll
              for (int dt = 0; dt < 2; ++dt) *(LAS u32x2*)(F.lds + ML_CT + (16 * dt + r16) * ML_RS + (32 * w + 16 * i + 4 * q4) * 2) = pack4(st[i][dt]);
              if (r16 == 0) *(LAS u32x2*)(F.lds + ML_CT + 32 * ML_RS + (32 * w + 16 * i + 4 * q4) * 2) = pack4(st[i][2]); } }
        for (int rp_ = 0; rp_ < ML_RWR; ++rp_) if (c + 1 < 32) ML_WRITE(kbn, vwn, gpn);
        __syncthreads();
    }
#undef ML_LOAD
#undef ML_GLOAD
#undef ML_GPREP
#undef ML_WRITE
}

__device__ __forceinline__ void p2b_finalize(const Ctx& F, guchar* ws) {
    int lane = F.lane; LAUNDER_V(lane); const int gw = F.vcu * NWAVES + F.wave, NGW = F.G * NWAVES;
    const gbf16* NUM = (const gbf16*)(ws + WS_NUM); gbf16* YC = (gbf16*)(ws + WS_YA) + (size_t)2 * M_ROWS * BW;
    for (int m = gw; m < M_ROWS; m += NGW) {
        float s = ((const gfloat*)(ws + WS_SSQC))[(size_t)m * 64 + lane];
        s += __shfl_xor(s, 1); s += __shfl_xor(s, 2); s += __shfl_xor(s, 4); s += __shfl_xor(s, 8);
        const float dn = ((const gfloat*)(ws + WS_DN))[(size_t)m * 4 + (lane >> 4)];
        const float inv = 1.0f / dn; const float sc = inv * rsqrtf(s * (1.0f / 512.0f) * inv * inv + NORM_EPS);
#pragma unroll
        for (int it = 0; it < 4; ++it) { const float f = __shfl(sc, 16 * it); const size_t o = (size_t)m * BW + (size_t)(it * 64 + lane) * 8;
            const u32x4 nb = *(const gu32x4*)(NUM + o); u32x4 y;
            y.x = cvt_pk_bf16(bf_lo(nb.x) * f, bf_hi(nb.x) * f); y.y = cvt_pk_bf16(bf_lo(nb.y) * f, bf_hi(nb.y) * f);
            y.z = cvt_pk_bf16(bf_lo(nb.z) * f, bf_hi(nb.z) * f); y.w = cvt_pk_bf16(bf_lo(nb.w) * f, bf_hi(nb.w) * f);
            *(gu32x4*)(YC + o) = y; }
    }
}
__device__ __forceinline__ void p4b_x1(const Ctx& F, guchar* ws, const gfloat* npost) {
    int lane = F.lane; LAUNDER_V(lane); const int gw = F.vcu * NWAVES + F.wave, NGW = F.G * NWAVES;
    const gbf16* OUT = (const gbf16*)(ws + WS_OUT); const gbf16* XB = (const gbf16*)(ws + WS_XB); gbf16* X1B = (gbf16*)(ws + WS_X1B);
    for (int m = gw; m < M_ROWS; m += NGW) {
        const float so = wave_sum(((const gfloat*)(ws + WS_OUTP))[(size_t)m * 64 + lane]), se = wave_sum(((const gfloat*)(ws + WS_ERP))[(size_t)m * 64 + lane]);
        const float rso = rsqrtf(so * (1.0f / DM) + NORM_EPS), rse = rsqrtf(se * (1.0f / DM) + NORM_EPS);
        if (lane == 0) { ((gfloat*)(ws + WS_RSO))[m] = rso; ((gfloat*)(ws + WS_RSE))[m] = rse; }
#pragma unroll
        for (int it = 0; it < 8; ++it) { const int c = (it * 64 + lane) * 8; const size_t o = (size_t)m * DM + c;
            const u32x4 xb = *(const gu32x4*)(XB + o), ob = *(const gu32x4*)(OUT + o); const f32x4 n0 = *(const gf32x4*)(npost + c), n1 = *(const gf32x4*)(npost + c + 4); u32x4 y;
            y.x = cvt_pk_bf16(bf_lo(xb.x) + bf_lo(ob.x) * rso * n0[0], bf_hi(xb.x) + bf_hi(ob.x) * rso * n0[1]);
            y.y = cvt_pk_bf16(bf_lo(xb.y) + bf_lo(ob.y) * rso * n0[2], bf_hi(xb.y) + bf_hi(ob.y) * rso * n0[3]);
            y.z = cvt_pk_bf16(bf_lo(xb.z) + bf_lo(ob.z) * rso * n1[0], bf_hi(xb.z) + bf_hi(ob.z) * rso * n1[1]);
            y.w = cvt_pk_bf16(bf_lo(xb.w) + bf_lo(ob.w) * rso * n1[2], bf_hi(xb.w) + bf_hi(ob.w) * rso * n1[3]);
            *(gu32x4*)(X1B + o) = y; }
    }
}

#ifndef REP_P0
#define REP_P0 1
#endif
#ifndef REP_P1
#define REP_P1 1
#endif
#ifndef REP_ML
#define REP_ML 1
#endif
#ifndef REP_SW
#define REP_SW 1
#endif
#ifndef REP_GM
#define REP_GM 1
#endif
#ifndef REP_P3
#define REP_P3 1
#endif
#ifndef REP_THIN
#define REP_THIN 1
#endif
#ifndef REP_BAR
#define REP_BAR 1
#endif
#ifndef REP_P4
#define REP_P4 1
#endif
__device__ __forceinline__ unsigned long long arg_ld(LAS unsigned char* lds, int i) {
    unsigned a = (unsigned)(ARGS_OFF + 8 * i); asm volatile("" : "+v"(a));
    const volatile LAS unsigned* q = (const volatile LAS unsigned*)(lds + a);
    const unsigned lo = q[0], hi = q[1];
    return ((unsigned long long)(unsigned)__builtin_amdgcn_readfirstlane((int)hi) << 32) | (unsigned)__builtin_amdgcn_readfirstlane((int)lo);
}
struct Args { const void* in[19]; float* out; unsigned char* ws; };
static_assert(sizeof(Args) == 21 * 8, "no padding in Args");

__global__ void __launch_bounds__(NTHREADS, 2) fwd_kernel(Args args) {
    extern __shared__ __attribute__((aligned(16))) unsigned char lds_raw[];
    Ctx F; F.lds = (LAS unsigned char*)lds_raw; F.tid = threadIdx.x; F.lane = F.tid & 63; F.wave = __builtin_amdgcn_readfirstlane(F.tid >> 6);
    F.G = gridDim.x; F.bx = blockIdx.x; { const int bx = blockIdx.x; F.vcu = (F.G % 8 == 0) ? (bx % 8) * (F.G / 8) + bx / 8 : bx; }
    guchar* ws0 = (guchar*)args.ws;
#define WSL() ({ guchar* w_ = ws0; LAUNDER_S(w_); w_; })
    volatile LAS unsigned* MISC = (volatile LAS unsigned*)(F.lds + MISC_OFF);
    if (F.tid < 32) MISC[F.tid] = 0u;
    __syncthreads();
    const XcdBarrier bar = xcd_barrier_post((unsigned*)(ws0 + WS_CTL) + CW_BAR, MISC);

    if (F.tid < 19) ((LAS unsigned long long*)(F.lds + ARGS_OFF))[F.tid] = (unsigned long long)args.in[F.tid];
    if (F.tid == 19) ((LAS unsigned long long*)(F.lds + ARGS_OFF))[19] = (unsigned long long)args.out;
    __syncthreads();
#define ARGP(T, i) ((T)arg_ld(F.lds, (i)))

#define FL() ({ Ctx f_ = F; LAUNDER_S(f_.lds); LAUNDER_S(f_.wave); LAUNDER_S(f_.vcu); LAUNDER_S(f_.G); LAUNDER_S(f_.bx); f_; })
#ifndef SKIP_P0
    for (int rep_ = 0; rep_ < REP_P0; ++rep_) { const Ctx Fp = FL(); guchar* ws = WSL(); p0_prologue(FL(), ARGP(const gfloat*, 0), ARGP(const gfloat*, 1), ARGP(const gint*, 2), ARGP(const gfloat*, 3), ARGP(const gfloat*, 4), ARGP(const gfloat*, 13), ARGP(const gfloat*, 14), ARGP(const gfloat*, 18), ARGP(const gfloat*, 16), ws); }
#endif
    for (int rb_ = 0; rb_ < REP_BAR; ++rb_) xcd_barrier(bar);

    for (int l = 0; l < NLAYER; ++l) {
        const gfloat* xin = l == 0 ? ARGP(const gfloat*, 0) : (const gfloat*)ARGP(gfloat*, 19);
#ifndef SKIP_P1
        for (int rep_ = 0; rep_ < REP_P1; ++rep_) { const Ctx Fp = FL(); guchar* ws = WSL(); const gfloat* ssq = l == 0 ? (const gfloat*)(ws + WS_SSQ0) : (const gfloat*)(ws + WS_CTL + CTL_SSQ1); pg8::SchedPlain S; S.T.init(M_ROWS / 256, NT_IN, Fp.G, Fp.bx); S.A = (const gchar*)(ws + WS_XB); S.B = (const gchar*)(ws + WS_WIN + (size_t)l * SZ_WIN);
          S.astep = (size_t)256 * DM * 2; S.bstep = (size_t)256 * DM * 2;
          pg8::EpiIn E{ssq, ws};
          pg8::gemm_phase<pg8::EpiIn, pg8::SchedPlain>(FL().lds, DM, DM, DM, S, E); }
#ifdef PROBE_P1CHEAP
        { const Ctx Fp = FL(); guchar* ws = WSL(); pg8::SchedPlain S; S.T.init(M_ROWS / 256, NT_IN, Fp.G, Fp.bx); S.A = (const gchar*)(ws + WS_XB); S.B = (const gchar*)(ws + WS_WIN + (size_t)l * SZ_WIN);
          S.astep = (size_t)256 * DM * 2; S.bstep = (size_t)256 * DM * 2;
          pg8::EpiSq E{(gbf16*)(ws + WS_END), (gfloat*)(ws + WS_END + (size_t)M_ROWS * 31488 * 2)};
          pg8::gemm_phase<pg8::EpiSq, pg8::SchedPlain>(FL().lds, DM, DM, DM, S, E); }
#endif
        { const Ctx Fq = FL(); const int nwg_ = (M_ROWS / 256) * NT_IN, rem_ = nwg_ % Fq.G;
          if (rem_ == 0 || Fq.bx >= rem_) { const int me = rem_ ? Fq.bx - rem_ : Fq.bx, nw = rem_ ? Fq.G - rem_ : Fq.G;
            { const Ctx Fp = FL(); guchar* ws = WSL(); pg8::SchedPlain S; S.T.init(M_ROWS / 256, DM / 256, nw, me); S.A = (const gchar*)(ws + WS_PB + (size_t)l * M_ROWS * 256 * 2); S.B = (const gchar*)(ws + WS_WPP + (size_t)l * SZ_WPP);
              S.astep = (size_t)256 * 256 * 2; S.bstep = (size_t)256 * 256 * 2;
              pg8::EpiSq E{(gbf16*)(ws + WS_ERAW), (gfloat*)(ws + WS_ERP)};
              pg8::gemm_phase<pg8::EpiSq, pg8::SchedPlain>(FL().lds, 256, 256, 256, S, E); }
            if (l == 0) tr_run(FL(), TR_DEFER0, TR_DEFER1, 0x7fffffff, 0x7fffffff, me, nw, ARGP(const gfloat*, 4), ARGP(const gfloat*, 3), ARGP(const gfloat*, 13), ARGP(const gfloat*, 14), ARGP(const gfloat*, 18), ARGP(const gfloat*, 16), WSL()); } }
#endif
        for (int rb_ = 0; rb_ < REP_BAR; ++rb_) xcd_barrier(bar);
#ifndef SKIP_ML
        for (int rep_ = 0; rep_ < REP_ML; ++rep_) { const Ctx Fp = FL(); guchar* ws = WSL(); for (int u = Fp.vcu; u < 256; u += Fp.G) mlstm_unit(Fp, u >> 6, (u >> 4) & 3, u & 15, ws, ARGP(const gfloat*, 10) + l * 4, ARGP(const gfloat*, 11) + l * 4, ARGP(const gfloat*, 12) + l * BW); }
#endif
#ifndef SKIP_SW
        for (int rep_ = 0; rep_ < REP_SW; ++rep_) { const Ctx Fp = FL(); guchar* ws = WSL(); for (int u = Fp.vcu; u < 256; u += Fp.G) swa_unit(Fp, u >> 6, (u >> 2) & 15, u & 3, ws, ARGP(const gfloat*, 9) + l * 32); }
#endif
#ifndef SKIP_GM
        for (int rep_ = 0; rep_ < REP_GM; ++rep_) { const Ctx Fp = FL(); guchar* ws = WSL(); for (int u = Fp.vcu; u < 512; u += Fp.G) gmlp_unit(Fp, u >> 7, (u >> 3) & 15, u & 7, ws, ARGP(const gfloat*, 5) + l * BW, ARGP(const gfloat*, 6) + l * BW, ARGP(const gfloat*, 7) + (size_t)l * 8 * 128 * 128, ARGP(const gfloat*, 8) + l * 8 * 128); }
#endif
        for (int rb_ = 0; rb_ < REP_BAR; ++rb_) xcd_barrier(bar);
#ifndef SKIP_P2B
        for (int rep_ = 0; rep_ < REP_THIN; ++rep_) p2b_finalize(FL(), WSL());
#endif
        for (int rb_ = 0; rb_ < REP_BAR; ++rb_) xcd_barrier(bar);
#ifndef PROBE_NOSTORE
#define PROBE_NOSTORE 0
#endif
#ifdef PROBE_K1024
        for (int rep_ = 0; rep_ < 4; ++rep_) { const Ctx Fp = FL(); guchar* ws = WSL(); pg8::SchedPlain S; S.T.init(M_ROWS / 256, DM / 256, Fp.G, Fp.bx); S.A = (const gchar*)(ws + WS_YA); S.B = (const gchar*)(ws + WS_WOUT + (size_t)l * SZ_WSQ);
          S.astep = (size_t)256 * DM * 2; S.bstep = (size_t)256 * DM * 2;
          pg8::EpiSq E{PROBE_NOSTORE ? (gbf16*)nullptr : (gbf16*)(ws + WS_END), (gfloat*)(ws + WS_END + (size_t)M_ROWS * 31488 * 2)};
          pg8::gemm_phase<pg8::EpiSq, pg8::SchedPlain>(FL().lds, 1024, DM, DM, S, E); }
#endif
#ifdef PROBE_P3CHEAP
        { const Ctx Fp = FL(); guchar* ws = WSL(); pg8::SchedBranch S; S.T.init(M_ROWS / 256, DM / 256, Fp.G, Fp.bx); S.A = (const gchar*)(ws + WS_YA); S.B = (const gchar*)(ws + WS_WBR + (size_t)l * SZ_WBR);
          S.astep = (size_t)256 * BW * 2; S.bstep = (size_t)256 * BW * 2; S.aseg = SZ_ROWS_BW; S.bseg = (size_t)DM * BW * 2;
          pg8::EpiSq E{(gbf16*)(ws + WS_END), (gfloat*)(ws + WS_END + (size_t)M_ROWS * 31488 * 2)};
          pg8::gemm_phase<pg8::EpiSq, pg8::SchedBranch>(FL().lds, BW, BW, BW, S, E); }
#endif
#ifndef SKIP_P3
        for (int rep_ = 0; rep_ < REP_P3; ++rep_) { const Ctx Fp = FL(); guchar* ws = WSL(); pg8::SchedBranch S; S.T.init(M_ROWS / 256, DM / 256, Fp.G, Fp.bx); S.A = (const gchar*)(ws + WS_YA); S.B = (const gchar*)(ws + WS_WBR + (size_t)l * SZ_WBR);
          S.astep = (size_t)256 * BW * 2; S.bstep = (size_t)256 * BW * 2; S.aseg = SZ_ROWS_BW; S.bseg = (size_t)DM * BW * 2;
          pg8::EpiBranch E{(const gbf16*)(ws + WS_G), (gbf16*)(ws + WS_MIX)};
          pg8::gemm_phase<pg8::EpiBranch, pg8::SchedBranch>(FL().lds, BW, BW, BW, S, E); }
#endif
        for (int rb_ = 0; rb_ < REP_BAR; ++rb_) xcd_barrier(bar);
#ifndef SKIP_P4
        for (int rep_ = 0; rep_ < REP_P4; ++rep_) { const Ctx Fp = FL(); guchar* ws = WSL(); pg8::SchedPlain S; S.T.init(M_ROWS / 256, DM / 256, Fp.G, Fp.bx); S.A = (const gchar*)(ws + WS_MIX); S.B = (const gchar*)(ws + WS_WOUT + (size_t)l * SZ_WSQ);
          S.astep = (size_t)256 * DM * 2; S.bstep = (size_t)256 * DM * 2;
          pg8::EpiSq E{(gbf16*)(ws + WS_OUT), (gfloat*)(ws + WS_OUTP)};
          pg8::gemm_phase<pg8::EpiSq, pg8::SchedPlain>(FL().lds, DM, DM, DM, S, E); }
#endif
        for (int rb_ = 0; rb_ < REP_BAR; ++rb_) xcd_barrier(bar);
#ifndef SKIP_P4B
        for (int rep_ = 0; rep_ < REP_THIN; ++rep_) p4b_x1(FL(), WSL(), ARGP(const gfloat*, 15) + l * DM);
#endif
        for (int rb_ = 0; rb_ < REP_BAR; ++rb_) xcd_barrier(bar);
#ifndef SKIP_P5
        { const Ctx Fp = FL(); guchar* ws = WSL(); pg8::SchedPlain S; S.T.init(M_ROWS / 256, DM / 256, Fp.G, Fp.bx); S.A = (const gchar*)(ws + WS_X1B); S.B = (const gchar*)(ws + WS_WPG + (size_t)l * SZ_WSQ);
          S.astep = (size_t)256 * DM * 2; S.bstep = (size_t)256 * DM * 2;
          pg8::EpiPle E{xin, ARGP(gfloat*, 19), (gbf16*)(ws + WS_XB), (const gbf16*)(ws + WS_OUT), (const gbf16*)(ws + WS_ERAW), (const gfloat*)(ws + WS_RSO), (const gfloat*)(ws + WS_RSE),
                        ARGP(const gfloat*, 15) + l * DM, ARGP(const gfloat*, 17) + l * DM, (gfloat*)(ws + WS_CTL + CTL_SSQ1), l == NLAYER - 1 ? 1 : 0};
          pg8::gemm_phase<pg8::EpiPle, pg8::SchedPlain>(FL().lds, DM, DM, DM, S, E); }
#endif
        if (l + 1 < NLAYER) for (int rb_ = 0; rb_ < REP_BAR; ++rb_) xcd_barrier(bar);
    }
}

extern "C" void kernel_launch(void* const* d_in, const int* in_sizes, int n_in, void* d_out, int out_size, void* d_ws, size_t ws_size, hipStream_t stream) {
    static int grid = 0;
    if (grid == 0) {
        if (n_in != 19 || out_size != M_ROWS * DM || ws_size < WS_END) { fprintf(stderr, "kernel_launch: unexpected problem (n_in %d, out %d, ws %zu, need %zu)\n", n_in, out_size, ws_size, (size_t)WS_END); grid = -1; return; }
        int dev = 0, cus = 0;
        if (hipGetDevice(&dev) != hipSuccess || hipDeviceGetAttribute(&cus, hipDeviceAttributeMultiprocessorCount, dev) != hipSuccess) { grid = -1; return; }
        if (hipFuncSetAttribute((const void*)fwd_kernel, hipFuncAttributeMaxDynamicSharedMemorySize, LDS_BYTES) != hipSuccess) { fprintf(stderr, "kernel_launch: hipFuncSetAttribute failed\n"); grid = -1; return; }
        int per_cu = 0; (void)hipOccupancyMaxActiveBlocksPerMultiprocessor(&per_cu, (const void*)fwd_kernel, NTHREADS, LDS_BYTES); (void)hipGetLastError();
        if (per_cu < 1) fprintf(stderr, "kernel_launch: occupancy query reports %d blocks per CU\n", per_cu);
        grid = cus > 256 ? 256 : cus;
    }
    if (grid < 0) return;
    (void)hipMemsetAsync((char*)d_ws + WS_CTL, 0, CTL_ZERO_BYTES, stream);
    Args a{};
    for (int i = 0; i < 19; ++i) a.in[i] = d_in[i];
    a.out = (float*)d_out; a.ws = (unsigned char*)d_ws;
    hipLaunchKernelGGL(fwd_kernel, dim3(grid), dim3(NTHREADS), LDS_BYTES, stream, a);
    const hipError_t le = hipPeekAtLastError();
    if (le != hipSuccess) fprintf(stderr, "kernel_launch: launch failed: %s\n", hipGetErrorName(le));
}
```

Before: 6.330 ms.

## Fuse SiLU gate multiply into input GEMM epilogue via interleaved weight tiles

The input-projection weight tiles are reordered so each GEMM tile holds interleaved u/z (gMLP) and o/z (mLSTM) column pairs. The epilogue can then apply gelu·silu or sigmoid·silu together and store one product, dropping the separate AZ/CZ buffers and their reloads in the gMLP and mLSTM kernels. Separately, the PLE epilogue's per-row sum-of-squares atomics are replaced with plain per-tile partial stores, reduced by a new thin pass behind an extra grid barrier. The mLSTM loop is also refactored into a macro step. This cuts global traffic and atomic contention at the cost of one more barrier and a reduction pass.

```diff
diff --git a/kernel.hip b/kernel.hip
--- a/kernel.hip
+++ b/kernel.hip
@@ -275,7 +275,8 @@
 constexpr size_t WS_RSO = WS_ERP + (size_t)M_ROWS * 64 * 4;
 constexpr size_t WS_RSE = WS_RSO + (size_t)M_ROWS * 4;
 constexpr size_t WS_X1B = WS_RSE + (size_t)M_ROWS * 4;
-constexpr size_t WS_END = WS_X1B + SZ_ROWS_D;
+constexpr size_t WS_XSP = WS_X1B + SZ_ROWS_D;
+constexpr size_t WS_END = WS_XSP + (size_t)M_ROWS * 64 * 4;
 static_assert(WS_WIN % 256 == 0 && WS_XB % 256 == 0 && WS_AU % 256 == 0 && WS_G % 256 == 0 && WS_YA % 256 == 0 && WS_MIX % 256 == 0 && WS_X1B % 256 == 0, "alignment");
 
 #ifndef EPIIN_NT
@@ -304,9 +305,8 @@
     __device__ __forceinline__ void operator()(f32x4 (&acc)[2][2][4][2], const Unit& u, int wr, int wc, int fr, int fq) const {
         const int pn = u.pn; const int row0 = u.pm * BM + wr * 64 + fr;
         size_t off; int ldc, t0, act; float sc = 1.f;
-        if (pn < 8)        { off = WS_AU; ldc = 2048; t0 = 0; act = 1; }
-        else if (pn < 16)  { off = WS_AV; ldc = 2048; t0 = 8; act = 5; }
-        else if (pn < 24)  { off = WS_AZ; ldc = 2048; t0 = 16; act = 2; }
+        if (pn < 16)       { off = WS_AU; ldc = 2048; t0 = 0; act = 6; }
+        else if (pn < 24)  { off = WS_AV; ldc = 2048; t0 = 16; act = 5; }
         else if (pn < 32)  { off = WS_BQ; ldc = 2048; t0 = 24; act = 0; }
         else if (pn < 33)  { off = WS_BK; ldc = 256; t0 = 32; act = 0; }
         else if (pn < 34)  { off = WS_BV; ldc = 256; t0 = 33; act = 0; }
@@ -314,8 +314,7 @@
         else if (pn < 46)  { off = WS_CQ; ldc = 1024; t0 = 42; act = 0; sc = 0.0625f; }
         else if (pn < 50)  { off = WS_CK; ldc = 1024; t0 = 46; act = 0; }
         else if (pn < 58)  { off = WS_CV; ldc = 2048; t0 = 50; act = 0; }
-        else if (pn < 66)  { off = WS_CO; ldc = 2048; t0 = 58; act = 3; }
-        else if (pn < 74)  { off = WS_CZ; ldc = 2048; t0 = 66; act = 2; }
+        else if (pn < 74)  { off = WS_CO; ldc = 2048; t0 = 58; act = 7; }
         else if (pn < 122) { off = WS_G; ldc = 12288; t0 = 74; act = 3; }
         else               { off = WS_IF; ldc = 8; t0 = 122; act = 4; }
         const int col0 = (pn - t0) * BM + wc * 32 + 8 * fq;
@@ -331,6 +330,26 @@
             return;
         }
         gbf16* base = (gbf16*)(ws + off);
+        if (act == 6 || act == 7) {
+            const int colp = (pn - t0) * HALF + wc * 32 + 8 * fq;
+#pragma unroll
+            for (int ai = 0; ai < 2; ++ai)
+#pragma unroll
+                for (int m = 0; m < 4; ++m) {
+                    const int row = row0 + ai * HALF + m * 16; const float rs = rsqrtf(ssq[row] * (1.0f / DM) + NORM_EPS);
+                    f32x4 a0 = acc[ai][0][m][0] * rs, a1 = acc[ai][0][m][1] * rs; const f32x4 z0 = acc[ai][1][m][0] * rs, z1 = acc[ai][1][m][1] * rs;
+                    if (act == 6) { const f32x2 a = gelu_pk((f32x2){a0[0], a0[1]}), b = gelu_pk((f32x2){a0[2], a0[3]}), c = gelu_pk((f32x2){a1[0], a1[1]}), d = gelu_pk((f32x2){a1[2], a1[3]});
+                        a0 = (f32x4){a.x, a.y, b.x, b.y}; a1 = (f32x4){c.x, c.y, d.x, d.y}; }
+                    else {
+#pragma unroll
+                        for (int j = 0; j < 4; ++j) { a0[j] = fsigmoid(a0[j]); a1[j] = fsigmoid(a1[j]); } }
+#pragma unroll
+                    for (int j = 0; j < 4; ++j) { a0[j] *= z0[j] * fsigmoid(z0[j]); a1[j] *= z1[j] * fsigmoid(z1[j]); }
+                    u32x4 w; w.x = cvt_pk_bf16(a0[0], a0[1]); w.y = cvt_pk_bf16(a0[2], a0[3]); w.z = cvt_pk_bf16(a1[0], a1[1]); w.w = cvt_pk_bf16(a1[2], a1[3]);
+                    *(gu32x4*)(base + (size_t)row * ldc + colp) = w;
+                }
+            return;
+        }
 #pragma unroll
         for (int ai = 0; ai < 2; ++ai)
 #pragma unroll
@@ -340,10 +359,10 @@
 #pragma unroll
                 for (int bj = 0; bj < 2; ++bj) {
                     f32x4 v0 = acc[ai][bj][m][0] * rs, v1 = acc[ai][bj][m][1] * rs;
-                    if (act == 1 || act == 5) {
+                    if (act == 5) {
                         f32x2 a = gelu_pk((f32x2){v0[0], v0[1]}), b = gelu_pk((f32x2){v0[2], v0[3]}), c = gelu_pk((f32x2){v1[0], v1[1]}), d = gelu_pk((f32x2){v1[2], v1[3]});
                         v0 = (f32x4){a.x, a.y, b.x, b.y}; v1 = (f32x4){c.x, c.y, d.x, d.y};
-                        if (act == 5) { ls += (v0[0] + v0[1]) + (v0[2] + v0[3]) + (v1[0] + v1[1]) + (v1[2] + v1[3]);
+                        { ls += (v0[0] + v0[1]) + (v0[2] + v0[3]) + (v1[0] + v1[1]) + (v1[2] + v1[3]);
                             lq += (v0[0] * v0[0] + v0[1] * v0[1]) + (v0[2] * v0[2] + v0[3] * v0[3]) + (v1[0] * v1[0] + v1[1] * v1[1]) + (v1[2] * v1[2] + v1[3] * v1[3]); }
                     } else if (act == 2) {
 #pragma unroll
@@ -357,7 +376,7 @@
                 }
                 if (act == 5) {
                     ls += __shfl_xor(ls, 16); ls += __shfl_xor(ls, 32); lq += __shfl_xor(lq, 16); lq += __shfl_xor(lq, 32);
-                    if (fq == 0) *(gf32x2*)(ws + WS_LNP + ((size_t)row * 32 + (pn - 8) * 4 + wc) * 8) = (f32x2){ls, lq};
+                    if (fq == 0) *(gf32x2*)(ws + WS_LNP + ((size_t)row * 32 + (pn - 16) * 4 + wc) * 8) = (f32x2){ls, lq};
                 }
             }
     }
@@ -446,7 +465,7 @@
                         *(gf32x4*)(XOUT + ro + col) = r;
                         if (!last) { u32x2 w; w.x = cvt_pk_bf16(r[0], r[1]); w.y = cvt_pk_bf16(r[2], r[3]); *(gu32x2*)(XB + ro + col) = w; }
                     }
-                if (!last) { q += __shfl_xor(q, 16); q += __shfl_xor(q, 32); if (fq == 0) (void)__hip_atomic_fetch_add(SSQN + row, q, __ATOMIC_RELAXED, __HIP_MEMORY_SCOPE_AGENT); }
+                if (!last) { q += __shfl_xor(q, 16); q += __shfl_xor(q, 32); if (fq == 0) SSQN[(size_t)row * 64 + u.pn * 4 + wc] = q; }
                 if (m & 1) asm volatile("" ::: "memory");
             }
     }
@@ -467,6 +486,8 @@
 __device__ __forceinline__ TrTile tr_decode(int it, const gfloat* w_in, const gfloat* norm_pre, const gfloat* w_branch, const gfloat* w_out, const gfloat* ple_gate, const gfloat* ple_proj, guchar* ws) {
     const int l = it / TR_PER_LAYER; int r = it - l * TR_PER_LAYER; TrTile t; int kt, ntile;
     if (r < 7808) { kt = r / 244; ntile = r - kt * 244; const int src = ntile < 116 ? ntile * 128 : ntile * 128 + 8;
+        if (ntile < 16) ntile = 2 * ntile; else if (ntile < 32) ntile = ntile + 16; else if (ntile < 48) ntile = 2 * (ntile - 32) + 1;
+        else if (ntile >= 116 && ntile < 132) ntile = 116 + 2 * (ntile - 116); else if (ntile >= 132 && ntile < 148) ntile = 116 + 2 * (ntile - 132) + 1;
         t.ldw = N_IN; t.K = DM; t.W = w_in + (size_t)l * DM * N_IN + (size_t)kt * 128 * N_IN + src; t.kscale = norm_pre + l * DM + kt * 128;
         t.WT = (gbf16*)(ws + WS_WIN + (size_t)l * SZ_WIN) + (size_t)ntile * 128 * DM + kt * 128; return t; }
     r -= 7808; t.kscale = nullptr; t.ldw = DM;
@@ -585,9 +606,9 @@
 #pragma unroll
     for (int n8 = 0; n8 < 8; ++n8) { const int t = 16 * n8 + r16; const float bsv = bsp[g * 128 + t]; const size_t ro = (size_t)(row0 + t) * BW + c0 + 32 * w + 4 * q4;
 #pragma unroll
-        for (int m = 0; m < 2; ++m) { const u32x2 ub = *(const gu32x2*)(AU + ro + 16 * m), zb = *(const gu32x2*)(AZ + ro + 16 * m);
+        for (int m = 0; m < 2; ++m) { const u32x2 ub = *(const gu32x2*)(AU + ro + 16 * m);
             const f32x4 a = acc[m][n8] + bsv; f32x4 y;
-            y[0] = a[0] * bf_lo(ub.x) * bf_lo(zb.x); y[1] = a[1] * bf_hi(ub.x) * bf_hi(zb.x); y[2] = a[2] * bf_lo(ub.y) * bf_lo(zb.y); y[3] = a[3] * bf_hi(ub.y) * bf_hi(zb.y);
+            y[0] = a[0] * bf_lo(ub.x); y[1] = a[1] * bf_hi(ub.x); y[2] = a[2] * bf_lo(ub.y); y[3] = a[3] * bf_hi(ub.y);
             *(gu32x2*)(YA + ro + 16 * m) = pack4(y); } }
     __syncthreads();
 }
@@ -729,126 +750,128 @@
         for (int dt = 0; dt < 3; ++dt) st[i][dt] = (f32x4){0.f, 0.f, 0.f, 0.f};
     float m_prev = 0.f;
     const float ibv = ibp[h], fbv = fbp[h];
-    const f32x4 ng0 = *(const gf32x4*)(norm_g + h * 512 + sl * 32 + 4 * q4), ng1 = *(const gf32x4*)(norm_g + h * 512 + sl * 32 + 16 + 4 * q4);
-    u32x4 qreg[4], kreg[4], vreg; float gi = 0.f, gf = 0.f;
-#define ML_LOAD(c) do { const int rc_ = rowb + (c) * 64; _Pragma("unroll") for (int k_ = 0; k_ < 4; ++k_) { const int it_ = tid + 512 * k_, s_ = it_ >> 5, ch_ = it_ & 31; \
-        qreg[k_] = *(const gu32x4*)(CQ + (size_t)(rc_ + s_) * 1024 + 8 * ch_); kreg[k_] = *(const gu32x4*)(CK + (size_t)(rc_ + s_) * 1024 + 8 * ch_); } \
-        if (tid < 256) vreg = *(const gu32x4*)(CV + (size_t)(rc_ + (tid >> 2)) * BW + 8 * (tid & 3)); } while (0)
+    u32x4 qra[4], kra[4], vra; float gi = 0.f, gf = 0.f;
+#define ML_LOAD(c, Q_, K_, V_) do { const int rc_ = rowb + (c) * 64; _Pragma("unroll") for (int k_ = 0; k_ < 4; ++k_) { const int it_ = tid + 512 * k_, s_ = it_ >> 5, ch_ = it_ & 31; \
+        Q_[k_] = *(const gu32x4*)(CQ + (size_t)(rc_ + s_) * 1024 + 8 * ch_); K_[k_] = *(const gu32x4*)(CK + (size_t)(rc_ + s_) * 1024 + 8 * ch_); } \
+        if (tid < 256) V_ = *(const gu32x4*)(CV + (size_t)(rc_ + (tid >> 2)) * BW + 8 * (tid & 3)); } while (0)
 #define ML_GLOAD(c) do { if (w == 7) { const int r_ = rowb + (c) * 64 + lane; gi = IFB[(size_t)r_ * 8 + h]; gf = IFB[(size_t)r_ * 8 + 4 + h]; } } while (0)
 #define ML_GPREP(par) do { if (w == 7) { const float ig_ = softcap15(gi + ibv); const float z_ = softcap15(gf + fbv); \
         const float lf_ = -(fmaxf(-z_, 0.f) + log1pf(__expf(-fabsf(z_)))); const float bc_ = wave_scan_add(lf_, lane); const float u_ = ig_ - bc_; const float pm_ = wave_scan_max(u_, lane); \
         const float Mv_ = fmaxf(m_prev, pm_); const float M63_ = __int_as_float(__builtin_amdgcn_readlane(__float_as_int(Mv_), 63)); const float g_ = __int_as_float(__builtin_amdgcn_readlane(__float_as_int(bc_), 63)); \
         LAS float* gp_ = (LAS float*)(F.lds + ML_GATE + (par) * ML_GSZ); gp_[lane] = u_; gp_[64 + lane] = Mv_; gp_[128 + lane] = __expf(m_prev - Mv_); gp_[192 + lane] = __expf(-(bc_ + Mv_)); \
         gp_[256 + lane] = __expf(u_ - M63_); if (lane == 0) gp_[320] = __expf(m_prev - M63_); m_prev = g_ + M63_; } } while (0)
-#define ML_WRITE(kb_, vw_, gpn_) do { _Pragma("unroll") for (int k_ = 0; k_ < 4; ++k_) { const int it_ = tid + 512 * k_, s_ = it_ >> 5, ch_ = it_ & 31; \
-        *(LAS u32x4*)(F.lds + ML_QL + s_ * ML_RS + ch_ * 16) = qreg[k_]; *(LAS u32x4*)(F.lds + (kb_) + s_ * ML_RS + ch_ * 16) = kreg[k_]; } \
-        if (tid < 256) { const int s_ = tid >> 2, ch_ = tid & 3; const unsigned e_[4] = {vreg.x, vreg.y, vreg.z, vreg.w}; const float ws_ = (gpn_)[256 + s_]; \
+#define ML_WRITE(kb_, vw_, gpn_, Q_, K_, V_) do { _Pragma("unroll") for (int k_ = 0; k_ < 4; ++k_) { const int it_ = tid + 512 * k_, s_ = it_ >> 5, ch_ = it_ & 31; \
+        *(LAS u32x4*)(F.lds + ML_QL + s_ * ML_RS + ch_ * 16) = Q_[k_]; *(LAS u32x4*)(F.lds + (kb_) + s_ * ML_RS + ch_ * 16) = K_[k_]; } \
+        if (tid < 256) { const int s_ = tid >> 2, ch_ = tid & 3; const unsigned e_[4] = {V_.x, V_.y, V_.z, V_.w}; const float ws_ = (gpn_)[256 + s_]; \
             _Pragma("unroll") for (int i_ = 0; i_ < 8; ++i_) { const unsigned hv_ = (e_[i_ >> 1] >> ((i_ & 1) * 16)) & 0xffffu; \
                 *(LAS bf16_t*)(F.lds + ML_VT + (8 * ch_ + i_) * ML_TS + 2 * s_) = (bf16_t)hv_; \
                 *(LAS bf16_t*)(F.lds + (vw_) + (8 * ch_ + i_) * ML_TS + 2 * s_) = (bf16_t)(cvt_pk_bf16(__uint_as_float(hv_ << 16) * ws_, 0.f) & 0xffffu); } \
             if (ch_ == 0) *(LAS bf16_t*)(F.lds + (vw_) + 32 * ML_TS + 2 * s_) = (bf16_t)(cvt_pk_bf16(ws_, 0.f) & 0xffffu); } } while (0)
-    ML_LOAD(0); ML_GLOAD(0);
+    ML_LOAD(0, qra, kra, vra); ML_GLOAD(0);
     ML_GPREP(0);
     ML_GLOAD(1);
     __syncthreads();
-    ML_WRITE(ML_KA, ML_VW, ((const LAS float*)(F.lds + ML_GATE)));
+    ML_WRITE(ML_KA, ML_VW, ((const LAS float*)(F.lds + ML_GATE)), qra, kra, vra);
     __syncthreads();
-    for (int c = 0; c < 32; ++c) {
-        const int par = c & 1; const LAS float* gp = (const LAS float*)(F.lds + ML_GATE + par * ML_GSZ);
-        const int vt = ML_VT, kb = par ? ML_KB : ML_KA, kbn = par ? ML_KA : ML_KB, vw = par ? ML_VW2 : ML_VW, vwn = par ? ML_VW : ML_VW2;
-        const LAS float* gpn = (const LAS float*)(F.lds + ML_GATE + (par ^ 1) * ML_GSZ);
-        const int rowc = rowb + c * 64;
-        if (c + 1 < 32) { ML_LOAD(c + 1); ML_GPREP(par ^ 1); if (c + 2 < 32) ML_GLOAD(c + 2); }
-        u32x2 ob0 = {0u, 0u}, ob1 = {0u, 0u}, zb0 = {0u, 0u}, zb1 = {0u, 0u};
-        if (w < 4) { const size_t ro = (size_t)(rowc + 16 * w + r16) * BW + 4 * q4;
-            ob0 = *(const gu32x2*)(CO + ro); ob1 = *(const gu32x2*)(CO + ro + 16); zb0 = *(const gu32x2*)(CZ + ro); zb1 = *(const gu32x2*)(CZ + ro + 16); }
-        f32x4 oacc[3];
-        for (int rp_ = 0; rp_ < ML_R1B; ++rp_) {
-#pragma unroll
-        for (int dt = 0; dt < 3; ++dt) oacc[dt] = (f32x4){0.f, 0.f, 0.f, 0.f};
-        if (w < 4) {
-            const int T = w;
-            bf16x8 bq[8];
-#pragma unroll
-            for (int ks = 0; ks < 8; ++ks) bq[ks] = *(const LAS bf16x8*)(F.lds + ML_QL + (16 * T + r16) * ML_RS + ks * 64 + q4 * 16);
-            f32x4 sa[4];
-#pragma unroll
-            for (int s4 = 0; s4 < 4; ++s4) { sa[s4] = (f32x4){0.f, 0.f, 0.f, 0.f};
-                if (s4 <= T) {
-#pragma unroll
-                    for (int ks = 0; ks < 8; ++ks) { const bf16x8 a = *(const LAS bf16x8*)(F.lds + kb + (16 * s4 + r16) * ML_RS + ks * 64 + q4 * 16); sa[s4] = MFMA16(a, bq[ks], sa[s4]); } } }
-            const int tl = 16 * T + r16; const float Mt = gp[64 + tl];
-#pragma unroll
-            for (int s4 = 0; s4 < 4; ++s4) { const f32x4 uu = *(const LAS f32x4*)(gp + 16 * s4 + 4 * q4);
-#pragma unroll
-                for (int e = 0; e < 4; ++e) { const int sl_ = 16 * s4 + 4 * q4 + e; sa[s4][e] = (sl_ <= tl) ? sa[s4][e] * __expf(uu[e] - Mt) : 0.f; } }
-#pragma unroll
-            for (int kk = 0; kk < 2; ++kk) { const bf16x8 pf = mk_frag(pack4(sa[2 * kk]), pack4(sa[2 * kk + 1]));
-#pragma unroll
-                for (int dt = 0; dt < 3; ++dt) { bf16x8 a;
-                    if (dt < 2) { const LAS unsigned char* vp = F.lds + vt + (16 * dt + r16) * ML_TS + (32 * kk + 4 * q4) * 2; a = mk_frag(*(const LAS u32x2*)vp, *(const LAS u32x2*)(vp + 32)); }
-                    else a = (r16 == 0) ? ones : zeros;
-                    oacc[dt] = MFMA16(a, pf, oacc[dt]); } }
-        } else {
-            const int T = w - 4; f32x4 ia[3];
-#pragma unroll
-            for (int dt = 0; dt < 3; ++dt) ia[dt] = (f32x4){0.f, 0.f, 0.f, 0.f};
-#pragma unroll
-            for (int ks = 0; ks < 8; ++ks) { const bf16x8 bqv = *(const LAS bf16x8*)(F.lds + ML_QL + (16 * T + r16) * ML_RS + ks * 64 + q4 * 16);
-#pragma unroll
-                for (int dt = 0; dt < 3; ++dt) { bf16x8 a;
-                    if (dt < 2) a = *(const LAS bf16x8*)(F.lds + ML_CT + (16 * dt + r16) * ML_RS + ks * 64 + q4 * 16);
-                    else { a = *(const LAS bf16x8*)(F.lds + ML_CT + 32 * ML_RS + ks * 64 + q4 * 16); if (r16 != 0) a = zeros; }
-                    ia[dt] = MFMA16(a, bqv, ia[dt]); } }
-            const int tl = 16 * T + r16;
-            *(LAS f32x4*)(F.lds + ML_X + tl * 144 + (4 * q4) * 4) = ia[0]; *(LAS f32x4*)(F.lds + ML_X + tl * 144 + (16 + 4 * q4) * 4) = ia[1];
-            if (q4 == 0) *(LAS f32x4*)(F.lds + ML_X + tl * 144 + 32 * 4) = ia[2];
-        }
-        }
-        __syncthreads();
-        if (w < 4) {
-            const int tl = 16 * w + r16; const float at = gp[128 + tl], en = gp[192 + tl];
-            const f32x4 x0 = *(const LAS f32x4*)(F.lds + ML_X + tl * 144 + (4 * q4) * 4), x1 = *(const LAS f32x4*)(F.lds + ML_X + tl * 144 + (16 + 4 * q4) * 4);
-            const float xd = *(const LAS float*)(F.lds + ML_X + tl * 144 + 32 * 4);
-            const f32x4 n0 = oacc[0] + x0 * at, n1 = oacc[1] + x1 * at;
-            float den = oacc[2][0] + xd * at; den = __shfl(den, r16);
-            float sq = (n0[0] * n0[0] + n0[1] * n0[1]) + (n0[2] * n0[2] + n0[3] * n0[3]) + (n1[0] * n1[0] + n1[1] * n1[1]) + (n1[2] * n1[2] + n1[3] * n1[3]);
-            sq += __shfl_xor(sq, 16); sq += __shfl_xor(sq, 32);
-            const size_t ro = (size_t)(rowc + tl) * BW + 4 * q4;
-            f32x4 t0, t1;
-            t0[0] = n0[0] * ng0[0] * bf_lo(ob0.x) * bf_lo(zb0.x); t0[1] = n0[1] * ng0[1] * bf_hi(ob0.x) * bf_hi(zb0.x); t0[2] = n0[2] * ng0[2] * bf_lo(ob0.y) * bf_lo(zb0.y); t0[3] = n0[3] * ng0[3] * bf_hi(ob0.y) * bf_hi(zb0.y);
-            t1[0] = n1[0] * ng1[0] * bf_lo(ob1.x) * bf_lo(zb1.x); t1[1] = n1[1] * ng1[1] * bf_hi(ob1.x) * bf_hi(zb1.x); t1[2] = n1[2] * ng1[2] * bf_lo(ob1.y) * bf_lo(zb1.y); t1[3] = n1[3] * ng1[3] * bf_hi(ob1.y) * bf_hi(zb1.y);
-            *(gu32x2*)(NUM + ro) = pack4(t0); *(gu32x2*)(NUM + ro + 16) = pack4(t1);
-            if (q4 == 0) { SSQC[(size_t)(rowc + tl) * 64 + h * 16 + sl] = sq; if (sl == 0) DNB[(size_t)(rowc + tl) * 4 + h] = fmaxf(fabsf(den), en); }
-        }
-        { const float dec = gp[320];
-#pragma unroll
-          for (int i = 0; i < 2; ++i)
-#pragma unroll
-              for (int dt = 0; dt < 3; ++dt) st[i][dt] = st[i][dt] * dec;
-#pragma unroll
-          for (int kk = 0; kk < 2; ++kk) { bf16x8 a[2], bv[3];
-#pragma unroll
-              for (int i = 0; i < 2; ++i) a[i] = tr_frag8(F.lds + kb, ML_RS, 32 * kk + 8 * q4, 32 * w + 16 * i, r16);
-#pragma unroll
-              for (int dt = 0; dt < 2; ++dt) bv[dt] = *(const LAS bf16x8*)(F.lds + vw + (16 * dt + r16) * ML_TS + kk * 64 + q4 * 16);
-              bv[2] = *(const LAS bf16x8*)(F.lds + vw + 32 * ML_TS + kk * 64 + q4 * 16); if (r16 != 0) bv[2] = zeros;
-#pragma unroll
-              for (int i = 0; i < 2; ++i)
-#pragma unroll
-                  for (int dt = 0; dt < 3; ++dt) st[i][dt] = MFMA16(a[i], bv[dt], st[i][dt]); }
-#pragma unroll
-          for (int i = 0; i < 2; ++i) {
-#pragma unroll
-              for (int dt = 0; dt < 2; ++dt) *(LAS u32x2*)(F.lds + ML_CT + (16 * dt + r16) * ML_RS + (32 * w + 16 * i + 4 * q4) * 2) = pack4(st[i][dt]);
-              if (r16 == 0) *(LAS u32x2*)(F.lds + ML_CT + 32 * ML_RS + (32 * w + 16 * i + 4 * q4) * 2) = pack4(st[i][2]); } }
-        for (int rp_ = 0; rp_ < ML_RWR; ++rp_) if (c + 1 < 32) ML_WRITE(kbn, vwn, gpn);
-        __syncthreads();
-    }
+#define ML_STEP(c, LQ_, LK_, LV_, WQ_, WK_, WV_) do { \
+        const int par = c & 1; const LAS float* gp = (const LAS float*)(F.lds + ML_GATE + par * ML_GSZ); \
+        const int vt = ML_VT, kb = par ? ML_KB : ML_KA, kbn = par ? ML_KA : ML_KB, vw = par ? ML_VW2 : ML_VW, vwn = par ? ML_VW : ML_VW2; \
+        const LAS float* gpn = (const LAS float*)(F.lds + ML_GATE + (par ^ 1) * ML_GSZ); \
+        const int rowc = rowb + c * 64; \
+        if (c + 1 < 32) { ML_LOAD(c + 1, LQ_, LK_, LV_); ML_GPREP(par ^ 1); if (c + 2 < 32) ML_GLOAD(c + 2); } \
+        u32x2 ob0 = {0u, 0u}, ob1 = {0u, 0u}; \
+        if (w < 4) { const size_t ro = (size_t)(rowc + 16 * w + r16) * BW + 4 * q4; \
+            ob0 = *(const gu32x2*)(CO + ro); ob1 = *(const gu32x2*)(CO + ro + 16); } \
+        f32x4 oacc[3]; \
+        for (int rp_ = 0; rp_ < ML_R1B; ++rp_) { \
+        _Pragma("unroll") \
+        for (int dt = 0; dt < 3; ++dt) oacc[dt] = (f32x4){0.f, 0.f, 0.f, 0.f}; \
+        if (w < 4) { \
+            const int T = w; \
+            bf16x8 bq[8]; \
+        _Pragma("unroll") \
+            for (int ks = 0; ks < 8; ++ks) bq[ks] = *(const LAS bf16x8*)(F.lds + ML_QL + (16 * T + r16) * ML_RS + ks * 64 + q4 * 16); \
+            f32x4 sa[4]; \
+        _Pragma("unroll") \
+            for (int s4 = 0; s4 < 4; ++s4) { sa[s4] = (f32x4){0.f, 0.f, 0.f, 0.f}; \
+                if (s4 <= T) { \
+        _Pragma("unroll") \
+                    for (int ks = 0; ks < 8; ++ks) { const bf16x8 a = *(const LAS bf16x8*)(F.lds + kb + (16 * s4 + r16) * ML_RS + ks * 64 + q4 * 16); sa[s4] = MFMA16(a, bq[ks], sa[s4]); } } } \
+            const int tl = 16 * T + r16; const float Mt = gp[64 + tl]; \
+        _Pragma("unroll") \
+            for (int s4 = 0; s4 < 4; ++s4) { const f32x4 uu = *(const LAS f32x4*)(gp + 16 * s4 + 4 * q4); \
+        _Pragma("unroll") \
+                for (int e = 0; e < 4; ++e) { const int sl_ = 16 * s4 + 4 * q4 + e; sa[s4][e] = (sl_ <= tl) ? sa[s4][e] * __expf(uu[e] - Mt) : 0.f; } } \
+        _Pragma("unroll") \
+            for (int kk = 0; kk < 2; ++kk) { const bf16x8 pf = mk_frag(pack4(sa[2 * kk]), pack4(sa[2 * kk + 1])); \
+        _Pragma("unroll") \
+                for (int dt = 0; dt < 3; ++dt) { bf16x8 a; \
+                    if (dt < 2) { const LAS unsigned char* vp = F.lds + vt + (16 * dt + r16) * ML_TS + (32 * kk + 4 * q4) * 2; a = mk_frag(*(const LAS u32x2*)vp, *(const LAS u32x2*)(vp + 32)); } \
+                    else a = (r16 == 0) ? ones : zeros; \
+                    oacc[dt] = MFMA16(a, pf, oacc[dt]); } } \
+        } else { \
+            const int T = w - 4; f32x4 ia[3]; \
+        _Pragma("unroll") \
+            for (int dt = 0; dt < 3; ++dt) ia[dt] = (f32x4){0.f, 0.f, 0.f, 0.f}; \
+        _Pragma("unroll") \
+            for (int ks = 0; ks < 8; ++ks) { const bf16x8 bqv = *(const LAS bf16x8*)(F.lds + ML_QL + (16 * T + r16) * ML_RS + ks * 64 + q4 * 16); \
+        _Pragma("unroll") \
+                for (int dt = 0; dt < 3; ++dt) { bf16x8 a; \
+                    if (dt < 2) a = *(const LAS bf16x8*)(F.lds + ML_CT + (16 * dt + r16) * ML_RS + ks * 64 + q4 * 16); \
+                    else { a = *(const LAS bf16x8*)(F.lds + ML_CT + 32 * ML_RS + ks * 64 + q4 * 16); if (r16 != 0) a = zeros; } \
+                    ia[dt] = MFMA16(a, bqv, ia[dt]); } } \
+            const int tl = 16 * T + r16; \
+            *(LAS f32x4*)(F.lds + ML_X + tl * 144 + (4 * q4) * 4) = ia[0]; *(LAS f32x4*)(F.lds + ML_X + tl * 144 + (16 + 4 * q4) * 4) = ia[1]; \
+            if (q4 == 0) *(LAS f32x4*)(F.lds + ML_X + tl * 144 + 32 * 4) = ia[2]; \
+        } \
+        } \
+        __syncthreads(); \
+        if (w < 4) { \
+            const int tl = 16 * w + r16; const float at = gp[128 + tl], en = gp[192 + tl]; \
+            const f32x4 x0 = *(const LAS f32x4*)(F.lds + ML_X + tl * 144 + (4 * q4) * 4), x1 = *(const LAS f32x4*)(F.lds + ML_X + tl * 144 + (16 + 4 * q4) * 4); \
+            const float xd = *(const LAS float*)(F.lds + ML_X + tl * 144 + 32 * 4); \
+            const f32x4 n0 = oacc[0] + x0 * at, n1 = oacc[1] + x1 * at; \
+            float den = oacc[2][0] + xd * at; den = __shfl(den, r16); \
+            float sq = (n0[0] * n0[0] + n0[1] * n0[1]) + (n0[2] * n0[2] + n0[3] * n0[3]) + (n1[0] * n1[0] + n1[1] * n1[1]) + (n1[2] * n1[2] + n1[3] * n1[3]); \
+            sq += __shfl_xor(sq, 16); sq += __shfl_xor(sq, 32); \
+            const size_t ro = (size_t)(rowc + tl) * BW + 4 * q4; \
+            const f32x4 ng0 = *(const gf32x4*)(norm_g + h * 512 + sl * 32 + 4 * q4), ng1 = *(const gf32x4*)(norm_g + h * 512 + sl * 32 + 16 + 4 * q4); \
+            f32x4 t0, t1; \
+            t0[0] = n0[0] * ng0[0] * bf_lo(ob0.x); t0[1] = n0[1] * ng0[1] * bf_hi(ob0.x); t0[2] = n0[2] * ng0[2] * bf_lo(ob0.y); t0[3] = n0[3] * ng0[3] * bf_hi(ob0.y); \
+            t1[0] = n1[0] * ng1[0] * bf_lo(ob1.x); t1[1] = n1[1] * ng1[1] * bf_hi(ob1.x); t1[2] = n1[2] * ng1[2] * bf_lo(ob1.y); t1[3] = n1[3] * ng1[3] * bf_hi(ob1.y); \
+            *(gu32x2*)(NUM + ro) = pack4(t0); *(gu32x2*)(NUM + ro + 16) = pack4(t1); \
+            if (q4 == 0) { SSQC[(size_t)(rowc + tl) * 64 + h * 16 + sl] = sq; if (sl == 0) DNB[(size_t)(rowc + tl) * 4 + h] = fmaxf(fabsf(den), en); } \
+        } \
+        { const float dec = gp[320]; \
+        _Pragma("unroll") \
+          for (int i = 0; i < 2; ++i) \
+        _Pragma("unroll") \
+              for (int dt = 0; dt < 3; ++dt) st[i][dt] = st[i][dt] * dec; \
+        _Pragma("unroll") \
+          for (int kk = 0; kk < 2; ++kk) { bf16x8 a[2], bv[3]; \
+        _Pragma("unroll") \
+              for (int i = 0; i < 2; ++i) a[i] = tr_frag8(F.lds + kb, ML_RS, 32 * kk + 8 * q4, 32 * w + 16 * i, r16); \
+        _Pragma("unroll") \
+              for (int dt = 0; dt < 2; ++dt) bv[dt] = *(const LAS bf16x8*)(F.lds + vw + (16 * dt + r16) * ML_TS + kk * 64 + q4 * 16); \
+              bv[2] = *(const LAS bf16x8*)(F.lds + vw + 32 * ML_TS + kk * 64 + q4 * 16); if (r16 != 0) bv[2] = zeros; \
+        _Pragma("unroll") \
+              for (int i = 0; i < 2; ++i) \
+        _Pragma("unroll") \
+                  for (int dt = 0; dt < 3; ++dt) st[i][dt] = MFMA16(a[i], bv[dt], st[i][dt]); } \
+        _Pragma("unroll") \
+          for (int i = 0; i < 2; ++i) { \
+        _Pragma("unroll") \
+              for (int dt = 0; dt < 2; ++dt) *(LAS u32x2*)(F.lds + ML_CT + (16 * dt + r16) * ML_RS + (32 * w + 16 * i + 4 * q4) * 2) = pack4(st[i][dt]); \
+              if (r16 == 0) *(LAS u32x2*)(F.lds + ML_CT + 32 * ML_RS + (32 * w + 16 * i + 4 * q4) * 2) = pack4(st[i][2]); } } \
+        for (int rp_ = 0; rp_ < ML_RWR; ++rp_) if (c + 1 < 32) ML_WRITE(kbn, vwn, gpn, WQ_, WK_, WV_); \
+        __syncthreads(); \
+    } while (0)
+    for (int c2 = 0; c2 < 32; ++c2) { ML_STEP(c2, qra, kra, vra, qra, kra, vra); }
 #undef ML_LOAD
 #undef ML_GLOAD
 #undef ML_GPREP
 #undef ML_WRITE
+#undef ML_STEP
 }
 
 __device__ __forceinline__ void p2b_finalize(const Ctx& F, guchar* ws) {
@@ -866,6 +889,10 @@
             y.z = cvt_pk_bf16(bf_lo(nb.z) * f, bf_hi(nb.z) * f); y.w = cvt_pk_bf16(bf_lo(nb.w) * f, bf_hi(nb.w) * f);
             *(gu32x4*)(YC + o) = y; }
     }
+}
+__device__ __forceinline__ void p5b_ssq(const Ctx& F, guchar* ws) {
+    int lane = F.lane; LAUNDER_V(lane); const int gw = F.vcu * NWAVES + F.wave, NGW = F.G * NWAVES;
+    for (int m = gw; m < M_ROWS; m += NGW) { const float s = wave_sum(((const gfloat*)(ws + WS_XSP))[(size_t)m * 64 + lane]); if (lane == 0) ((gfloat*)(ws + WS_CTL + CTL_SSQ1))[m] = s; }
 }
 __device__ __forceinline__ void p4b_x1(const Ctx& F, guchar* ws, const gfloat* npost) {
     int lane = F.lane; LAUNDER_V(lane); const int gw = F.vcu * NWAVES + F.wave, NGW = F.G * NWAVES;
@@ -949,19 +976,19 @@
         for (int rep_ = 0; rep_ < REP_P1; ++rep_) { const Ctx Fp = FL(); guchar* ws = WSL(); const gfloat* ssq = l == 0 ? (const gfloat*)(ws + WS_SSQ0) : (const gfloat*)(ws + WS_CTL + CTL_SSQ1); pg8::SchedPlain S; S.T.init(M_ROWS / 256, NT_IN, Fp.G, Fp.bx); S.A = (const gchar*)(ws + WS_XB); S.B = (const gchar*)(ws + WS_WIN + (size_t)l * SZ_WIN);
           S.astep = (size_t)256 * DM * 2; S.bstep = (size_t)256 * DM * 2;
           pg8::EpiIn E{ssq, ws};
-          pg8::gemm_phase<pg8::EpiIn, pg8::SchedPlain>(FL().lds, DM, DM, DM, S, E); }
+          pg8::gemm_phase<pg8::EpiIn, pg8::SchedPlain>(Fp.lds, DM, DM, DM, S, E); }
 #ifdef PROBE_P1CHEAP
         { const Ctx Fp = FL(); guchar* ws = WSL(); pg8::SchedPlain S; S.T.init(M_ROWS / 256, NT_IN, Fp.G, Fp.bx); S.A = (const gchar*)(ws + WS_XB); S.B = (const gchar*)(ws + WS_WIN + (size_t)l * SZ_WIN);
           S.astep = (size_t)256 * DM * 2; S.bstep = (size_t)256 * DM * 2;
           pg8::EpiSq E{(gbf16*)(ws + WS_END), (gfloat*)(ws + WS_END + (size_t)M_ROWS * 31488 * 2)};
-          pg8::gemm_phase<pg8::EpiSq, pg8::SchedPlain>(FL().lds, DM, DM, DM, S, E); }
+          pg8::gemm_phase<pg8::EpiSq, pg8::SchedPlain>(Fp.lds, DM, DM, DM, S, E); }
 #endif
         { const Ctx Fq = FL(); const int nwg_ = (M_ROWS / 256) * NT_IN, rem_ = nwg_ % Fq.G;
           if (rem_ == 0 || Fq.bx >= rem_) { const int me = rem_ ? Fq.bx - rem_ : Fq.bx, nw = rem_ ? Fq.G - rem_ : Fq.G;
             { const Ctx Fp = FL(); guchar* ws = WSL(); pg8::SchedPlain S; S.T.init(M_ROWS / 256, DM / 256, nw, me); S.A = (const gchar*)(ws + WS_PB + (size_t)l * M_ROWS * 256 * 2); S.B = (const gchar*)(ws + WS_WPP + (size_t)l * SZ_WPP);
               S.astep = (size_t)256 * 256 * 2; S.bstep = (size_t)256 * 256 * 2;
               pg8::EpiSq E{(gbf16*)(ws + WS_ERAW), (gfloat*)(ws + WS_ERP)};
-              pg8::gemm_phase<pg8::EpiSq, pg8::SchedPlain>(FL().lds, 256, 256, 256, S, E); }
+              pg8::gemm_phase<pg8::EpiSq, pg8::SchedPlain>(Fp.lds, 256, 256, 256, S, E); }
             if (l == 0) tr_run(FL(), TR_DEFER0, TR_DEFER1, 0x7fffffff, 0x7fffffff, me, nw, ARGP(const gfloat*, 4), ARGP(const gfloat*, 3), ARGP(const gfloat*, 13), ARGP(const gfloat*, 14), ARGP(const gfloat*, 18), ARGP(const gfloat*, 16), WSL()); } }
 #endif
         for (int rb_ = 0; rb_ < REP_BAR; ++rb_) xcd_barrier(bar);
@@ -986,40 +1013,47 @@
         for (int rep_ = 0; rep_ < 4; ++rep_) { const Ctx Fp = FL(); guchar* ws = WSL(); pg8::SchedPlain S; S.T.init(M_ROWS / 256, DM / 256, Fp.G, Fp.bx); S.A = (const gchar*)(ws + WS_YA); S.B = (const gchar*)(ws + WS_WOUT + (size_t)l * SZ_WSQ);
           S.astep = (size_t)256 * DM * 2; S.bstep = (size_t)256 * DM * 2;
           pg8::EpiSq E{PROBE_NOSTORE ? (gbf16*)nullptr : (gbf16*)(ws + WS_END), (gfloat*)(ws + WS_END + (size_t)M_ROWS * 31488 * 2)};
-          pg8::gemm_phase<pg8::EpiSq, pg8::SchedPlain>(FL().lds, 1024, DM, DM, S, E); }
+          pg8::gemm_phase<pg8::EpiSq, pg8::SchedPlain>(Fp.lds, 1024, DM, DM, S, E); }
 #endif
 #ifdef PROBE_P3CHEAP
         { const Ctx Fp = FL(); guchar* ws = WSL(); pg8::SchedBranch S; S.T.init(M_ROWS / 256, DM / 256, Fp.G, Fp.bx); S.A = (const gchar*)(ws + WS_YA); S.B = (const gchar*)(ws + WS_WBR + (size_t)l * SZ_WBR);
           S.astep = (size_t)256 * BW * 2; S.bstep = (size_t)256 * BW * 2; S.aseg = SZ_ROWS_BW; S.bseg = (size_t)DM * BW * 2;
           pg8::EpiSq E{(gbf16*)(ws + WS_END), (gfloat*)(ws + WS_END + (size_t)M_ROWS * 31488 * 2)};
-          pg8::gemm_phase<pg8::EpiSq, pg8::SchedBranch>(FL().lds, BW, BW, BW, S, E); }
+          pg8::gemm_phase<pg8::EpiSq, pg8::SchedBranch>(Fp.lds, BW, BW, BW, S, E); }
 #endif
 #ifndef SKIP_P3
         for (int rep_ = 0; rep_ < REP_P3; ++rep_) { const Ctx Fp = FL(); guchar* ws = WSL(); pg8::SchedBranch S; S.T.init(M_ROWS / 256, DM / 256, Fp.G, Fp.bx); S.A = (const gchar*)(ws + WS_YA); S.B = (const gchar*)(ws + WS_WBR + (size_t)l * SZ_WBR);
           S.astep = (size_t)256 * BW * 2; S.bstep = (size_t)256 * BW * 2; S.aseg = SZ_ROWS_BW; S.bseg = (size_t)DM * BW * 2;
           pg8::EpiBranch E{(const gbf16*)(ws + WS_G), (gbf16*)(ws + WS_MIX)};
-          pg8::gemm_phase<pg8::EpiBranch, pg8::SchedBranch>(FL().lds, BW, BW, BW, S, E); }
+          pg8::gemm_phase<pg8::EpiBranch, pg8::SchedBranch>(Fp.lds, BW, BW, BW, S, E); }
 #endif
         for (int rb_ = 0; rb_ < REP_BAR; ++rb_) xcd_barrier(bar);
 #ifndef SKIP_P4
         for (int rep_ = 0; rep_ < REP_P4; ++rep_) { const Ctx Fp = FL(); guchar* ws = WSL(); pg8::SchedPlain S; S.T.init(M_ROWS / 256, DM / 256, Fp.G, Fp.bx); S.A = (const gchar*)(ws + WS_MIX); S.B = (const gchar*)(ws + WS_WOUT + (size_t)l * SZ_WSQ);
           S.astep = (size_t)256 * DM * 2; S.bstep = (size_t)256 * DM * 2;
           pg8::EpiSq E{(gbf16*)(ws + WS_OUT), (gfloat*)(ws + WS_OUTP)};
-          pg8::gemm_phase<pg8::EpiSq, pg8::SchedPlain>(FL().lds, DM, DM, DM, S, E); }
+          pg8::gemm_phase<pg8::EpiSq, pg8::SchedPlain>(Fp.lds, DM, DM, DM, S, E); }
 #endif
         for (int rb_ = 0; rb_ < REP_BAR; ++rb_) xcd_barrier(bar);
 #ifndef SKIP_P4B
         for (int rep_ = 0; rep_ < REP_THIN; ++rep_) p4b_x1(FL(), WSL(), ARGP(const gfloat*, 15) + l * DM);
 #endif
         for (int rb_ = 0; rb_ < REP_BAR; ++rb_) xcd_barrier(bar);
+#ifdef PROBE_P5
+        { const Ctx Fp = FL(); guchar* ws = WSL(); pg8::SchedPlain S; S.T.init(M_ROWS / 256, DM / 256, Fp.G, Fp.bx); S.A = (const gchar*)(ws + WS_X1B); S.B = (const gchar*)(ws + WS_WPG + (size_t)l * SZ_WSQ);
+          S.astep = (size_t)256 * DM * 2; S.bstep = (size_t)256 * DM * 2;
+          pg8::EpiPle E{xin, (gfloat*)(ws + WS_END), (gbf16*)(ws + WS_END + (size_t)M_ROWS * DM * 4), (const gbf16*)(ws + WS_OUT), (const gbf16*)(ws + WS_ERAW), (const gfloat*)(ws + WS_RSO), (const gfloat*)(ws + WS_RSE),
+                        ARGP(const gfloat*, 15) + l * DM, ARGP(const gfloat*, 17) + l * DM, (gfloat*)(ws + WS_END + (size_t)M_ROWS * DM * 6), 0};
+          pg8::gemm_phase<pg8::EpiPle, pg8::SchedPlain>(Fp.lds, DM, DM, DM, S, E); }
+#endif
 #ifndef SKIP_P5
         { const Ctx Fp = FL(); guchar* ws = WSL(); pg8::SchedPlain S; S.T.init(M_ROWS / 256, DM / 256, Fp.G, Fp.bx); S.A = (const gchar*)(ws + WS_X1B); S.B = (const gchar*)(ws + WS_WPG + (size_t)l * SZ_WSQ);
           S.astep = (size_t)256 * DM * 2; S.bstep = (size_t)256 * DM * 2;
           pg8::EpiPle E{xin, ARGP(gfloat*, 19), (gbf16*)(ws + WS_XB), (const gbf16*)(ws + WS_OUT), (const gbf16*)(ws + WS_ERAW), (const gfloat*)(ws + WS_RSO), (const gfloat*)(ws + WS_RSE),
-                        ARGP(const gfloat*, 15) + l * DM, ARGP(const gfloat*, 17) + l * DM, (gfloat*)(ws + WS_CTL + CTL_SSQ1), l == NLAYER - 1 ? 1 : 0};
-          pg8::gemm_phase<pg8::EpiPle, pg8::SchedPlain>(FL().lds, DM, DM, DM, S, E); }
-#endif
-        if (l + 1 < NLAYER) for (int rb_ = 0; rb_ < REP_BAR; ++rb_) xcd_barrier(bar);
+                        ARGP(const gfloat*, 15) + l * DM, ARGP(const gfloat*, 17) + l * DM, (gfloat*)(ws + WS_XSP), l == NLAYER - 1 ? 1 : 0};
+          pg8::gemm_phase<pg8::EpiPle, pg8::SchedPlain>(Fp.lds, DM, DM, DM, S, E); }
+#endif
+        if (l + 1 < NLAYER) { for (int rb_ = 0; rb_ < REP_BAR; ++rb_) xcd_barrier(bar); p5b_ssq(FL(), WSL()); for (int rb_ = 0; rb_ < REP_BAR; ++rb_) xcd_barrier(bar); }
     }
 }
 
```

Result: no change. 6.273 ms (-0.9%).
